# Performance work log

Hardware: AMD Instinct MI355X
Metric: run time of the kernel (lower is better)

Reference implementation:

```python
"""One inference step of a hybrid autoregressive decoder trunk (DEPTH layers) run for a prompt group
and a sample group that share the same weights.

Per layer (post-norm, DeepNorm residual scaling, adaLN conditioning from c):
  shift1, scale1, gate1, shift2, scale2, gate2 = split(silu(c) @ w_ada + b_ada)
  u = x * (1 + scale1) + shift1                      # shared input of both token mixers
  z = u @ w_in  -> [pool | q | f | i | out_gate | gate_A | gate_B] column partition
  A: causal multi-scale pooling (windows 2,4,8,16 on four channel groups, cumulative-sum form),
     (mean - token) -> per-group linear map -> per-channel scale
  B: HGRN2 recurrence per head: f = lb + (1-lb)*sigmoid(f_in), S_t = diag(f_t) S_{t-1} + (1-f_t) i_t^T,
     o_t = S_t^T silu(q_t), per-head RMSNorm, swish output gate (chunkwise, exact per token)
  merged = sigmoid(gate_A) * (A @ w_a) + sigmoid(gate_B) * (B @ w_b);  mix = merged @ w_out
  x = LayerNorm(ALPHA * x + gate1 * mix)
  x = LayerNorm(ALPHA * x + gate2 * SwiGLU(x * (1 + scale2) + shift2))

Inputs
  x_prompt   (BATCH, SEQ, D_MODEL)            positions 0..SEQ-1
  x_sample   (DEC_BATCH, DEC_SEQ, D_MODEL)    positions PAST_LEN..PAST_LEN+DEC_SEQ-1
  state_pool (DEPTH, DEC_BATCH, POOL_BUF, D_POOL)                 last POOL_BUF pooling-input rows
  state_hgrn (DEPTH, DEC_BATCH, N_HEADS, HEAD_DIM, HEAD_DIM)      HGRN2 matrix state
  c_prompt   (BATCH, D_MODEL), c_sample (DEC_BATCH, D_MODEL)
  per-layer weights with a leading DEPTH axis
Returns the tuple
  (y_prompt        (BATCH, SEQ, D_MODEL),
   y_sample        (DEC_BATCH, DEC_SEQ, D_MODEL),
   new_pool_prompt (DEPTH, BATCH, POOL_BUF, D_POOL),
   new_hgrn_prompt (DEPTH, BATCH, N_HEADS, HEAD_DIM, HEAD_DIM),
   new_pool_sample (DEPTH, DEC_BATCH, POOL_BUF, D_POOL),
   new_hgrn_sample (DEPTH, DEC_BATCH, N_HEADS, HEAD_DIM, HEAD_DIM))
"""
import jax, jax.numpy as jnp
from jax import lax

D_MODEL = 1024
BATCH = 8
SEQ = 2048
DEPTH = 1
DEC_BATCH = 128
DEC_SEQ = 8
PAST_LEN = 16384

POOL_WINDOWS = (2, 4, 8, 16)
N_POOL_GROUPS = len(POOL_WINDOWS)
POOL_GROUP = D_MODEL // 8
D_POOL = N_POOL_GROUPS * POOL_GROUP
POOL_BUF = max(POOL_WINDOWS) - 1
HEAD_DIM = 128
D_HGRN = D_MODEL
N_HEADS = D_HGRN // HEAD_DIM
CHUNK = 64
D_FF = ((8 * D_MODEL // 3 + 255) // 256) * 256
D_IN = D_POOL + 4 * D_HGRN + 2 * D_MODEL
ALPHA = (2.0 * DEPTH) ** 0.25
BETA = (8.0 * DEPTH) ** -0.25
LN_EPS = 1e-5
RMS_EPS = 1e-6


def layer_norm(x, g, b):
    xf = x.astype(jnp.float32)
    mu = jnp.mean(xf, axis=-1, keepdims=True)
    var = jnp.mean(jnp.square(xf - mu), axis=-1, keepdims=True)
    return ((xf - mu) * lax.rsqrt(var + LN_EPS) * g + b).astype(x.dtype)


def pool_mixer(u, buf, start, w_pool_grp, pool_scale):
    """u: (B, L, D_POOL); buf: (B, POOL_BUF, D_POOL) rows preceding u. Trailing-window means
    (count = number of valid positions) minus the token, per-group linear map, per-channel scale."""
    L = u.shape[1]
    ext = jnp.concatenate([buf.astype(u.dtype), u], axis=1).astype(jnp.float32)
    cs = jnp.concatenate([jnp.zeros_like(ext[:, :1]), jnp.cumsum(ext, axis=1)], axis=1)
    end = cs[:, POOL_BUF + 1:]
    pos = start + jnp.arange(L)
    uf = u.astype(jnp.float32)
    outs = []
    for gi, w in enumerate(POOL_WINDOWS):
        sl = slice(gi * POOL_GROUP, (gi + 1) * POOL_GROUP)
        begin = cs[:, POOL_BUF + 1 - w: POOL_BUF + 1 - w + L, sl]
        cnt = jnp.minimum(pos + 1, w).astype(jnp.float32)[None, :, None]
        mean = (end[..., sl] - begin) / cnt
        outs.append(jnp.einsum('blc,cd->bld', mean - uf[..., sl], w_pool_grp[gi]))
    y = jnp.concatenate(outs, axis=-1) * pool_scale
    return y.astype(u.dtype), ext[:, -POOL_BUF:].astype(u.dtype)


def chunked_gated_recurrence(q, k, v, logf, s0):
    """Exact per-token recurrence S_t = diag(exp(logf_t)) S_{t-1} + k_t v_t^T, o_t = S_t^T q_t,
    evaluated chunkwise. q, k, logf: (B, L, H, K); v: (B, L, H, V); s0: (B, H, K, V)."""
    B, L, H, K = q.shape
    V = v.shape[-1]
    C = CHUNK if L % CHUNK == 0 else L
    N = L // C
    rs = lambda t: t.reshape(B, N, C, H, t.shape[-1])
    q, k, v, logf = rs(q), rs(k), rs(v), rs(logf)
    b = jnp.cumsum(logf, axis=2)
    qd = q * jnp.exp(b)
    kd = k * jnp.exp(-b)
    kt = k * jnp.exp(b[:, :, -1:] - b)
    causal = jnp.tril(jnp.ones((C, C), dtype=bool))
    att = jnp.where(causal, jnp.einsum('bnthk,bnshk->bnhts', qd, kd), 0.0)
    o_intra = jnp.einsum('bnhts,bnshv->bnthv', att, v)
    chunk_decay = jnp.moveaxis(jnp.exp(b[:, :, -1]), 1, 0)
    chunk_kv = jnp.moveaxis(jnp.einsum('bnshk,bnshv->bnhkv', kt, v), 1, 0)

    def step(s, inp):
        dec, kv = inp
        return dec[..., None] * s + kv, s

    s_final, s_starts = lax.scan(step, s0, (chunk_decay, chunk_kv))
    o_inter = jnp.einsum('bnthk,nbhkv->bnthv', qd, s_starts)
    return (o_intra + o_inter).reshape(B, L, H, V), s_final


def hgrn2_mixer(z_q, z_f, z_i, z_og, s0, lb, hgrn_norm_w):
    B, L, _ = z_q.shape
    f32 = jnp.float32
    heads = lambda t: t.reshape(B, L, N_HEADS, HEAD_DIM)
    q = heads(jax.nn.silu(z_q.astype(f32)))
    f = lb + (1.0 - lb) * jax.nn.sigmoid(z_f.astype(f32))
    k = heads(1.0 - f)
    logf = heads(jnp.log(f))
    v = heads(z_i.astype(f32))
    o, s_new = chunked_gated_recurrence(q, k, v, logf, s0.astype(f32))
    o = o * lax.rsqrt(jnp.mean(jnp.square(o), axis=-1, keepdims=True) + RMS_EPS)
    o = o.reshape(B, L, D_HGRN) * hgrn_norm_w * jax.nn.silu(z_og.astype(f32))
    return o.astype(z_q.dtype), s_new.astype(s0.dtype)


def trunk_layer(x, c, pool_buf, hgrn_s, start, lb,
                w_ada, b_ada, w_in, w_pool_grp, pool_scale, hgrn_norm_w,
                w_a, w_b, w_out, ln1_g, ln1_b, w_gate, w_up, w_down, ln2_g, ln2_b):
    mod = jax.nn.silu(c) @ w_ada + b_ada
    sh1, sc1, g1, sh2, sc2, g2 = jnp.split(mod[:, None, :], 6, axis=-1)
    u = x * (1 + sc1) + sh1
    z = u @ w_in
    z_pool, z_q, z_f, z_i, z_og, z_ga, z_gb = jnp.split(
        z, [D_POOL, D_POOL + D_HGRN, D_POOL + 2 * D_HGRN, D_POOL + 3 * D_HGRN,
            D_POOL + 4 * D_HGRN, D_POOL + 4 * D_HGRN + D_MODEL], axis=-1)
    y_pool, new_buf = pool_mixer(z_pool, pool_buf, start, w_pool_grp, pool_scale)
    y_hgrn, new_s = hgrn2_mixer(z_q, z_f, z_i, z_og, hgrn_s, lb, hgrn_norm_w)
    merged = jax.nn.sigmoid(z_ga) * (y_pool @ w_a) + jax.nn.sigmoid(z_gb) * (y_hgrn @ w_b)
    x = layer_norm(ALPHA * x + g1 * (merged @ w_out), ln1_g, ln1_b)
    h = x * (1 + sc2) + sh2
    ffn = (jax.nn.silu(h @ w_gate) * (h @ w_up)) @ w_down
    x = layer_norm(ALPHA * x + g2 * ffn, ln2_g, ln2_b)
    return x, new_buf, new_s


def setup_inputs(seed: int = 0) -> dict:
    key = jax.random.key(seed)
    ks = jax.random.split(key, 24)
    nrm = lambda k, shape, s: jax.random.normal(k, shape, jnp.float32) * s
    Dl = DEPTH
    return {
        "x_prompt": nrm(ks[0], (BATCH, SEQ, D_MODEL), 1.0),
        "x_sample": nrm(ks[1], (DEC_BATCH, DEC_SEQ, D_MODEL), 1.0),
        "state_pool": nrm(ks[2], (Dl, DEC_BATCH, POOL_BUF, D_POOL), 1.0),
        "state_hgrn": nrm(ks[3], (Dl, DEC_BATCH, N_HEADS, HEAD_DIM, HEAD_DIM), 0.5),
        "c_prompt": nrm(ks[4], (BATCH, D_MODEL), 1.0),
        "c_sample": nrm(ks[5], (DEC_BATCH, D_MODEL), 1.0),
        "w_ada": nrm(ks[6], (Dl, D_MODEL, 6 * D_MODEL), 0.5 * D_MODEL ** -0.5),
        "b_ada": nrm(ks[7], (Dl, 6 * D_MODEL), 0.01),
        "w_in": nrm(ks[8], (Dl, D_MODEL, D_IN), D_MODEL ** -0.5),
        "w_pool_grp": nrm(ks[9], (Dl, N_POOL_GROUPS, POOL_GROUP, POOL_GROUP), POOL_GROUP ** -0.5),
        "pool_scale": 1.0 + nrm(ks[10], (Dl, D_POOL), 0.1),
        "lb_logits": nrm(ks[11], (Dl + 1, D_HGRN), 0.1),
        "hgrn_norm_w": 1.0 + nrm(ks[12], (Dl, D_HGRN), 0.1),
        "w_a": nrm(ks[13], (Dl, D_POOL, D_MODEL), BETA * D_POOL ** -0.5),
        "w_b": nrm(ks[14], (Dl, D_HGRN, D_MODEL), BETA * D_HGRN ** -0.5),
        "w_out": nrm(ks[15], (Dl, D_MODEL, D_MODEL), BETA * D_MODEL ** -0.5),
        "ln1_g": 1.0 + nrm(ks[16], (Dl, D_MODEL), 0.1),
        "ln1_b": nrm(ks[17], (Dl, D_MODEL), 0.01),
        "w_gate": nrm(ks[18], (Dl, D_MODEL, D_FF), D_MODEL ** -0.5),
        "w_up": nrm(ks[19], (Dl, D_MODEL, D_FF), D_MODEL ** -0.5),
        "w_down": nrm(ks[20], (Dl, D_FF, D_MODEL), BETA * D_FF ** -0.5),
        "ln2_g": 1.0 + nrm(ks[21], (Dl, D_MODEL), 0.1),
        "ln2_b": nrm(ks[22], (Dl, D_MODEL), 0.01),
    }


def reference(x_prompt, x_sample, state_pool, state_hgrn, c_prompt, c_sample,
              w_ada, b_ada, w_in, w_pool_grp, pool_scale, lb_logits, hgrn_norm_w,
              w_a, w_b, w_out, ln1_g, ln1_b, w_gate, w_up, w_down, ln2_g, ln2_b):
    lb_all = jnp.cumsum(jax.nn.softmax(lb_logits.astype(jnp.float32), axis=0), axis=0)
    xp, xs = x_prompt, x_sample
    pool_p, hgrn_p, pool_s, hgrn_s = [], [], [], []
    for l in range(DEPTH):
        params = (w_ada[l], b_ada[l], w_in[l], w_pool_grp[l], pool_scale[l], hgrn_norm_w[l],
                  w_a[l], w_b[l], w_out[l], ln1_g[l], ln1_b[l], w_gate[l], w_up[l], w_down[l],
                  ln2_g[l], ln2_b[l])
        buf0 = jnp.zeros((xp.shape[0], POOL_BUF, D_POOL), xp.dtype)
        s0 = jnp.zeros((xp.shape[0], N_HEADS, HEAD_DIM, HEAD_DIM), state_hgrn.dtype)
        xp, bp, sp = trunk_layer(xp, c_prompt, buf0, s0, 0, lb_all[l], *params)
        xs, bs, ss = trunk_layer(xs, c_sample, state_pool[l], state_hgrn[l], PAST_LEN, lb_all[l], *params)
        pool_p.append(bp)
        hgrn_p.append(sp)
        pool_s.append(bs)
        hgrn_s.append(ss)
    return (xp, xs, jnp.stack(pool_p), jnp.stack(hgrn_p), jnp.stack(pool_s), jnp.stack(hgrn_s))
```

## Files before the change

### kernel.hip

```cpp
#include <hip/hip_runtime.h>
#include <hip/hip_cooperative_groups.h>
#include <cstdio>
namespace cg = cooperative_groups;

#ifndef N_LAUNCH_MODE
#define N_LAUNCH_MODE 0
#endif

constexpr int DM = 1024, NTOK = 17408, NPTOK = 16384, SEQ = 2048, NBP = 8, NBS = 128, DSEQ = 8;
constexpr int DIN = 6656, DFF = 2816, DPOOL = 512, NH = 8, HD = 128, PBUF = 15, NMODC = 6144;
constexpr float ALPHA = 1.1892071150027210f;
constexpr float LN_EPS = 1e-5f, RMS_EPS = 1e-6f;
constexpr int NSEG = 4, SEGLEN = SEQ / NSEG, CH = 64, NCHSEG = SEGLEN / CH;
constexpr size_t O_YP = 0, O_YS = 16777216, O_PP = 17825792, O_HP = 17887232, O_PS = 18935808, O_HS = 19918848;
constexpr size_t S35 = 35651584;
constexpr size_t WS_WIN = 0, WS_WADA = 13631488, WS_WEFF = 26214400, WS_WB = 27262976, WS_WOUT = 29360128, WS_WGU = 31457280,
                 WS_WDN = 42991616, WS_CACT = 48758784, WS_MOD = 49283072, WS_QS = 55574528, WS_ZF = WS_QS + S35, WS_OG = WS_ZF + S35,
                 WS_VV = WS_OG + S35, WS_GB = WS_VV + S35, WS_DMB = WS_GB + S35, WS_NEED = WS_VV + 98041856;
constexpr size_t WS_SLOC = 0, WS_SDEC = 16777216;
constexpr int LDS_BYTES = 131072 + 16;
constexpr size_t WS_BAR = 260571136;
#define DIAG 0
#if DIAG
#define DG(x) (x)
#else
#define DG(x) 1.0f
#endif

struct Params {
    const float* in[23];
    float* out;
    unsigned char* ws;
};
namespace pg8 {
#define PG8_LAS __attribute__((address_space(3)))
typedef unsigned short bf16_t;
typedef short bf16x8 __attribute__((ext_vector_type(8)));
typedef float f32x4 __attribute__((ext_vector_type(4)));
typedef unsigned u32x4 __attribute__((ext_vector_type(4)));
typedef unsigned u32x2 __attribute__((ext_vector_type(2)));
constexpr int BM = 256, BK = 64, HALF = 128, HTB = HALF * BK * 2, STAGE_BYTES = 8 * HTB, NXCD = 8, WGM = 8;
__host__ __device__ __forceinline__ int lds_byte(int r, int c) { const int st = (r >> 4) * 2 + (c >> 5), rr = r & 15, cc = c & 31, ob = rr * 64 + cc * 2; return st * 1024 + (ob ^ (((ob >> 9) & 1) << 5)); }
__host__ __device__ __forceinline__ void stage_rc(int b, int& R, int& C) { const int st = b / 1024, sb = b % 1024, swz = sb ^ (((sb >> 9) & 1) << 5); R = (st >> 1) * 16 + swz / 64; C = (st & 1) * 32 + (swz % 64) / 2; }
__host__ __device__ __forceinline__ int perm32(int rho) { const int n = rho >> 4, i = rho & 15; return 8 * (i >> 2) + 4 * n + (i & 3); }
struct Unit { int pm, pn; };
struct Gemm { const bf16_t* A; const bf16_t* Bt; int M, N, K; };
struct StaticOrder {
    int nM, nN, nwg, G, c;
    __host__ __device__ void init(int M, int N, int G_, int c_) { nM = M / BM; nN = N / BM; nwg = nM * nN; G = G_; c = c_; }
    __host__ __device__ bool next(int i, Unit& u) const {
        const long L = (long)i * G + c; if (L >= nwg) return false;
        int wgid = (int)L; { const int q = nwg / NXCD, r = nwg % NXCD, xcd = wgid % NXCD, off = wgid / NXCD; wgid = (xcd < r ? xcd * (q + 1) : r * (q + 1) + (xcd - r) * q) + off; }
        const int nig = WGM * nN, gid = wgid / nig, fm = gid * WGM, gsz = (nM - fm) < WGM ? (nM - fm) : WGM;
        u.pm = fm + ((wgid % nig) % gsz); u.pn = (wgid % nig) / gsz; return true;
    }
    __device__ __forceinline__ void a_ready(const Unit&) const {}
    __device__ __forceinline__ void done(const Unit&) const {}
};
__device__ __forceinline__ unsigned cvt_pk_bf16(float lo, float hi) { unsigned r; asm volatile("v_cvt_pk_bf16_f32 %0, %1, %2" : "=v"(r) : "v"(lo), "v"(hi)); return r; }
template <class Epi, class Sched>
__device__ __forceinline__ void gemm_phase(PG8_LAS unsigned char* lds, const Gemm g, const Sched& S, const Epi& E) {
    const int tid = threadIdx.x, wid = __builtin_amdgcn_readfirstlane(tid >> 6), lane = tid & 63, wr = wid >> 2, wc = wid & 3, fr = lane & 15, fq = lane >> 4;
    const int K = g.K, nt = K / BK;
    unsigned voffA[2], voffB[2];
#pragma unroll
    for (int i = 0; i < 2; ++i) { int R, C; stage_rc(tid * 16 + i * 8192, R, C); const int Rb = Epi::PERM ? ((R & ~31) + perm32(R & 31)) : R;
        voffA[i] = (unsigned)(R * K + C) * 2u; voffB[i] = (unsigned)(Rb * K + C) * 2u; }
    const size_t kstep = (size_t)(BK * 2);
    const size_t hstep = (size_t)HALF * K * 2;
    const size_t tstep = 2 * hstep;
    const unsigned ldsw = (unsigned)wid * 1024u;
    const int aoff = lds_byte(wr * 64 + fr, fq * 8), boff = lds_byte(wc * 32 + fr, fq * 8);
#define PG8_SA(b, h) (((b) * 2 + (h)) * HTB)
#define PG8_SB(b, h) ((4 + (b) * 2 + (h)) * HTB)
#define PG8_STAGE(bufoff, gbase, voff) do { _Pragma("unroll") for (int _i = 0; _i < 2; ++_i) \
        __builtin_amdgcn_global_load_lds((const unsigned*)((const char*)(gbase) + (voff)[_i]), (PG8_LAS unsigned*)(lds + (bufoff) + ldsw + _i * 8192), 16, 0, 0); } while (0)
#define PG8_LDA(dst, b, h) do { _Pragma("unroll") for (int m = 0; m < 4; ++m) _Pragma("unroll") for (int k = 0; k < 2; ++k) dst[m][k] = *(const PG8_LAS bf16x8*)(lds + PG8_SA(b, h) + aoff + m * 2048 + k * 1024); } while (0)
#define PG8_LDB(dst, b, h) do { _Pragma("unroll") for (int n = 0; n < 2; ++n) _Pragma("unroll") for (int k = 0; k < 2; ++k) dst[n][k] = *(const PG8_LAS bf16x8*)(lds + PG8_SB(b, h) + boff + n * 2048 + k * 1024); } while (0)
#define PG8_MMA(ai, bj, At, Bt) do { __builtin_amdgcn_s_setprio(1); _Pragma("unroll") for (int m = 0; m < 4; ++m) _Pragma("unroll") for (int n = 0; n < 2; ++n) _Pragma("unroll") for (int k = 0; k < 2; ++k) \
        acc[ai][bj][m][n] = __builtin_amdgcn_mfma_f32_16x16x32_bf16(Bt[n][k], At[m][k], acc[ai][bj][m][n], 0, 0, 0); __builtin_amdgcn_s_setprio(0); } while (0)
#define PG8_WAIT_V(n) asm volatile("s_waitcnt vmcnt(" #n ")" ::: "memory")
#define PG8_WAIT_L(n) asm volatile("s_waitcnt lgkmcnt(" #n ")" ::: "memory")
#define PG8_BAR __builtin_amdgcn_s_barrier()
#define PG8_SCHED __builtin_amdgcn_sched_barrier(0)
    Unit cur, nxt; int ui = 0;
    if (!S.next(0, cur)) return;
    f32x4 acc[2][2][4][2];
#pragma unroll
    for (int a = 0; a < 2; ++a)
#pragma unroll
        for (int b = 0; b < 2; ++b)
#pragma unroll
            for (int m = 0; m < 4; ++m)
#pragma unroll
                for (int n = 0; n < 2; ++n) acc[a][b][m][n] = (f32x4){0.f, 0.f, 0.f, 0.f};
    bf16x8 At[4][2], B0[2][2], B1[2][2];
    const char* cA = (const char*)g.A + (size_t)cur.pm * tstep; const char* cB = (const char*)g.Bt + (size_t)cur.pn * tstep;
    S.a_ready(cur);
    PG8_STAGE(PG8_SB(0, 0), cB, voffB); PG8_STAGE(PG8_SA(0, 0), cA, voffA); PG8_STAGE(PG8_SB(0, 1), cB + hstep, voffB); PG8_STAGE(PG8_SA(0, 1), cA + hstep, voffA);
    if (wr == 1) PG8_BAR;
    PG8_WAIT_V(4); PG8_BAR;
    PG8_STAGE(PG8_SB(1, 0), cB + kstep, voffB); PG8_STAGE(PG8_SA(1, 0), cA + kstep, voffA); PG8_STAGE(PG8_SB(1, 1), cB + hstep + kstep, voffB);
    PG8_WAIT_V(6); PG8_BAR;
    for (;;) {
        const bool has_next = S.next(ui + 1, nxt);
        const char* nA = has_next ? (const char*)g.A + (size_t)nxt.pm * tstep : cA; const char* nB = has_next ? (const char*)g.Bt + (size_t)nxt.pn * tstep : cB;
        for (int t = 0; t < nt; t += 2) {
            const bool last = (t == nt - 2);
            const char* a1 = cA + (size_t)(t + 1) * kstep;
            const char* a2 = last ? nA : cA + (size_t)(t + 2) * kstep; const char* b2 = last ? nB : cB + (size_t)(t + 2) * kstep;
            const char* a3 = a2 + kstep; const char* b3 = b2 + kstep;
            if (last && has_next) S.a_ready(nxt);
            PG8_LDB(B0, 0, 0); PG8_SCHED; PG8_LDA(At, 0, 0); PG8_STAGE(PG8_SA(1, 1), a1 + hstep, voffA);
            PG8_WAIT_L(8); PG8_BAR; PG8_WAIT_L(0); PG8_MMA(0, 0, At, B0); PG8_BAR; PG8_SCHED;
            PG8_LDB(B1, 0, 1); PG8_STAGE(PG8_SB(0, 0), b2, voffB);
            PG8_BAR; PG8_WAIT_L(0); PG8_MMA(0, 1, At, B1); PG8_BAR;
            PG8_LDA(At, 0, 1); PG8_STAGE(PG8_SA(0, 0), a2, voffA);
            PG8_BAR; PG8_WAIT_L(0); PG8_MMA(1, 0, At, B0); PG8_BAR; PG8_SCHED;
            PG8_STAGE(PG8_SB(0, 1), b2 + hstep, voffB);
            PG8_WAIT_V(6); PG8_BAR; PG8_MMA(1, 1, At, B1); PG8_BAR;
            PG8_LDB(B0, 1, 0); PG8_SCHED; PG8_LDA(At, 1, 0); PG8_STAGE(PG8_SA(0, 1), a2 + hstep, voffA);
            PG8_WAIT_L(8); PG8_BAR; PG8_WAIT_L(0); PG8_MMA(0, 0, At, B0); PG8_BAR; PG8_SCHED;
            PG8_LDB(B1, 1, 1); PG8_STAGE(PG8_SB(1, 0), b3, voffB);
            PG8_BAR; PG8_WAIT_L(0); PG8_MMA(0, 1, At, B1); PG8_BAR;
            PG8_LDA(At, 1, 1); PG8_STAGE(PG8_SA(1, 0), a3, voffA);
            PG8_BAR; PG8_WAIT_L(0); PG8_MMA(1, 0, At, B0); PG8_BAR; PG8_SCHED;
            PG8_STAGE(PG8_SB(1, 1), b3 + hstep, voffB);
            PG8_WAIT_V(6); PG8_BAR; PG8_MMA(1, 1, At, B1); PG8_BAR;
        }
        if constexpr (!Epi::AFTER_DRAIN) { E(acc, cur, wr, wc, fr, fq); S.done(cur); }
        if (!has_next) break;
#pragma unroll
        for (int a = 0; a < 2; ++a)
#pragma unroll
            for (int b = 0; b < 2; ++b)
#pragma unroll
                for (int m = 0; m < 4; ++m)
#pragma unroll
                    for (int n = 0; n < 2; ++n) acc[a][b][m][n] = (f32x4){0.f, 0.f, 0.f, 0.f};
        cur = nxt; cA = nA; cB = nB; ++ui;
    }
    PG8_WAIT_V(0);
    if (wr == 0) PG8_BAR;
    PG8_BAR;
    if constexpr (Epi::AFTER_DRAIN) { E.fused(acc, cur, wr, wc, fr, fq, lds, wid, lane); S.done(cur); }
#undef PG8_SA
#undef PG8_SB
#undef PG8_STAGE
#undef PG8_LDA
#undef PG8_LDB
#undef PG8_MMA
#undef PG8_WAIT_V
#undef PG8_WAIT_L
#undef PG8_BAR
#undef PG8_SCHED
}
}

using pg8::bf16_t; using pg8::bf16x8; using pg8::f32x4; using pg8::u32x4; using pg8::u32x2; using pg8::cvt_pk_bf16;
#define LAS __attribute__((address_space(3)))

__device__ __forceinline__ float sigm(float x) { return __builtin_amdgcn_rcpf(1.f + __expf(-x)); }
__device__ __forceinline__ float silu_(float x) { return x * sigm(x); }
__device__ __forceinline__ float bf2f(unsigned b) { return __uint_as_float(b << 16); }
__device__ __forceinline__ bf16_t f2bf(float f) { unsigned u = __float_as_uint(f); u += 0x7FFFu + ((u >> 16) & 1u); return (bf16_t)(u >> 16); }
__device__ __forceinline__ int mrow_of(int tok) { return tok < NPTOK ? (tok >> 11) : 8 + ((tok - NPTOK) >> 3); }
__device__ __forceinline__ u32x4 pack8(const f32x4 a, const f32x4 b) { u32x4 r; r[0] = cvt_pk_bf16(a[0], a[1]); r[1] = cvt_pk_bf16(a[2], a[3]); r[2] = cvt_pk_bf16(b[0], b[1]); r[3] = cvt_pk_bf16(b[2], b[3]); return r; }
__device__ __forceinline__ void unpack8(const u32x4 r, f32x4& a, f32x4& b) {
    a[0] = bf2f(r[0] & 0xffffu); a[1] = __uint_as_float(r[0] & 0xffff0000u); a[2] = bf2f(r[1] & 0xffffu); a[3] = __uint_as_float(r[1] & 0xffff0000u);
    b[0] = bf2f(r[2] & 0xffffu); b[1] = __uint_as_float(r[2] & 0xffff0000u); b[2] = bf2f(r[3] & 0xffffu); b[3] = __uint_as_float(r[3] & 0xffff0000u); }

#define EPI_LOOP_ROWS _Pragma("unroll") for (int ai = 0; ai < 2; ++ai) _Pragma("unroll") for (int m = 0; m < 4; ++m)
struct EpiAda {
    static constexpr bool PERM = false, AFTER_DRAIN = false;
    float* C; const float* bias;
    __device__ __forceinline__ void operator()(const f32x4 (&acc)[2][2][4][2], const pg8::Unit& u, int wr, int wc, int fr, int fq) const {
        const int row0 = u.pm * 256 + wr * 64 + fr, col0 = u.pn * 256 + wc * 32 + 4 * fq;
        EPI_LOOP_ROWS { float* rowp = C + (size_t)(row0 + ai * 128 + m * 16) * NMODC + col0;
#pragma unroll
            for (int bj = 0; bj < 2; ++bj)
#pragma unroll
                for (int n = 0; n < 2; ++n) *(f32x4*)(rowp + bj * 128 + n * 16) = acc[ai][bj][m][n] + *(const f32x4*)(bias + col0 + bj * 128 + n * 16); }
    }
};
struct EpiZ {
    static constexpr bool PERM = true, AFTER_DRAIN = false;
    float* zp; bf16_t *qs, *zf, *vv, *og, *ga, *gb; const float* nw;
    __device__ __forceinline__ void operator()(const f32x4 (&acc)[2][2][4][2], const pg8::Unit& u, int wr, int wc, int fr, int fq) const {
        const int row0 = u.pm * 256 + wr * 64 + fr;
        if (u.pn < 2) {
            const int col0 = u.pn * 256 + wc * 32 + 8 * fq;
            EPI_LOOP_ROWS { float* rowp = zp + (size_t)(row0 + ai * 128 + m * 16) * DPOOL + col0;
#pragma unroll
                for (int bj = 0; bj < 2; ++bj) { *(f32x4*)(rowp + bj * 128) = acc[ai][bj][m][0]; *(f32x4*)(rowp + bj * 128 + 4) = acc[ai][bj][m][1]; } }
            return;
        }
        const int seg = (u.pn - 2) >> 2, col0 = ((u.pn - 2) & 3) * 256 + wc * 32 + 8 * fq;
        bf16_t* dst = seg == 0 ? qs : seg == 1 ? zf : seg == 2 ? vv : seg == 3 ? og : seg == 4 ? ga : gb;
        f32x4 w0[2], w1[2];
#pragma unroll
        for (int bj = 0; bj < 2; ++bj) { w0[bj] = (f32x4){1.f, 1.f, 1.f, 1.f}; w1[bj] = w0[bj]; if (seg == 3) { w0[bj] = *(const f32x4*)(nw + col0 + bj * 128); w1[bj] = *(const f32x4*)(nw + col0 + bj * 128 + 4); } }
        EPI_LOOP_ROWS { bf16_t* rowp = dst + (size_t)(row0 + ai * 128 + m * 16) * DM + col0;
#pragma unroll
            for (int bj = 0; bj < 2; ++bj) { f32x4 v0 = acc[ai][bj][m][0], v1 = acc[ai][bj][m][1];
                if (seg == 0 || seg == 3) {
#pragma unroll
                    for (int i = 0; i < 4; ++i) { v0[i] = silu_(v0[i]) * w0[bj][i]; v1[i] = silu_(v1[i]) * w1[bj][i]; }
                } else if (seg >= 4) {
#pragma unroll
                    for (int i = 0; i < 4; ++i) { v0[i] = sigm(v0[i]); v1[i] = sigm(v1[i]); }
                }
                *(u32x4*)(rowp + bj * 128) = pack8(v0, v1); } }
    }
};
struct EpiP {
    static constexpr bool PERM = true, AFTER_DRAIN = false;
    float* tmp; const bf16_t* ga;
    __device__ __forceinline__ void small4(int row, int col, const f32x4 v) const { const size_t ro = (size_t)row * DM + col; const u32x2 g = *(const u32x2*)(ga + ro);
        f32x4 gf; gf[0] = bf2f(g[0] & 0xffffu); gf[1] = __uint_as_float(g[0] & 0xffff0000u); gf[2] = bf2f(g[1] & 0xffffu); gf[3] = __uint_as_float(g[1] & 0xffff0000u); *(f32x4*)(tmp + ro) = v * gf; }
    __device__ __forceinline__ void operator()(const f32x4 (&acc)[2][2][4][2], const pg8::Unit& u, int wr, int wc, int fr, int fq) const {
        const int row0 = u.pm * 256 + wr * 64 + fr, col0 = u.pn * 256 + wc * 32 + 8 * fq;
        EPI_LOOP_ROWS { const size_t ro = (size_t)(row0 + ai * 128 + m * 16) * DM + col0;
#pragma unroll
            for (int bj = 0; bj < 2; ++bj) { f32x4 g0, g1; unpack8(*(const u32x4*)(ga + ro + bj * 128), g0, g1);
                *(f32x4*)(tmp + ro + bj * 128) = acc[ai][bj][m][0] * g0; *(f32x4*)(tmp + ro + bj * 128 + 4) = acc[ai][bj][m][1] * g1; } }
    }
};
struct EpiM {
    static constexpr bool PERM = true, AFTER_DRAIN = false;
    const float* tmp; const bf16_t* gb; bf16_t* mrg;
    __device__ __forceinline__ void small4(int row, int col, const f32x4 v) const { const size_t ro = (size_t)row * DM + col; const u32x2 g = *(const u32x2*)(gb + ro);
        f32x4 gf; gf[0] = bf2f(g[0] & 0xffffu); gf[1] = __uint_as_float(g[0] & 0xffff0000u); gf[2] = bf2f(g[1] & 0xffffu); gf[3] = __uint_as_float(g[1] & 0xffff0000u);
        const f32x4 t = *(const f32x4*)(tmp + ro) + v * gf; u32x2 o; o[0] = cvt_pk_bf16(t[0], t[1]); o[1] = cvt_pk_bf16(t[2], t[3]); *(u32x2*)(mrg + ro) = o; }
    __device__ __forceinline__ void operator()(const f32x4 (&acc)[2][2][4][2], const pg8::Unit& u, int wr, int wc, int fr, int fq) const {
        const int row0 = u.pm * 256 + wr * 64 + fr, col0 = u.pn * 256 + wc * 32 + 8 * fq;
        EPI_LOOP_ROWS { const size_t ro = (size_t)(row0 + ai * 128 + m * 16) * DM + col0;
#pragma unroll
            for (int bj = 0; bj < 2; ++bj) { f32x4 g0, g1; unpack8(*(const u32x4*)(gb + ro + bj * 128), g0, g1);
                const f32x4 t0 = *(const f32x4*)(tmp + ro + bj * 128), t1 = *(const f32x4*)(tmp + ro + bj * 128 + 4);
                *(u32x4*)(mrg + ro + bj * 128) = pack8(t0 + acc[ai][bj][m][0] * g0, t1 + acc[ai][bj][m][1] * g1); } }
    }
};
struct EpiRes {
    static constexpr bool PERM = false, AFTER_DRAIN = false;
    const float* resp; const float* ress; const float* mod; int goff; float* r;
    __device__ __forceinline__ void small4(int row, int col, const f32x4 v) const { const float* xr = row < NPTOK ? resp + (size_t)row * DM : ress + (size_t)(row - NPTOK) * DM;
        *(f32x4*)(r + (size_t)row * DM + col) = *(const f32x4*)(xr + col) * ALPHA + *(const f32x4*)(mod + (size_t)mrow_of(row) * NMODC + goff + col) * v; }
    __device__ __forceinline__ void operator()(const f32x4 (&acc)[2][2][4][2], const pg8::Unit& u, int wr, int wc, int fr, int fq) const {
        const int row0 = u.pm * 256 + wr * 64 + fr, col0 = u.pn * 256 + wc * 32 + 4 * fq;
        EPI_LOOP_ROWS { const int row = row0 + ai * 128 + m * 16; const float* xr = row < NPTOK ? resp + (size_t)row * DM : ress + (size_t)(row - NPTOK) * DM;
            const float* gr = mod + (size_t)mrow_of(row) * NMODC + goff + col0; float* rr = r + (size_t)row * DM + col0;
#pragma unroll
            for (int bj = 0; bj < 2; ++bj)
#pragma unroll
                for (int n = 0; n < 2; ++n) { const int o = bj * 128 + n * 16; *(f32x4*)(rr + o) = *(const f32x4*)(xr + col0 + o) * ALPHA + *(const f32x4*)(gr + o) * acc[ai][bj][m][n]; } }
    }
};
struct EpiGU {
    static constexpr bool PERM = true, AFTER_DRAIN = false;
    bf16_t* act;
    __device__ __forceinline__ void operator()(const f32x4 (&acc)[2][2][4][2], const pg8::Unit& u, int wr, int wc, int fr, int fq) const {
        const int row0 = u.pm * 256 + wr * 64 + fr, col0 = (u.pn * 256 + wc * 32 + 8 * fq) >> 1;
        EPI_LOOP_ROWS { bf16_t* rowp = act + (size_t)(row0 + ai * 128 + m * 16) * DFF + col0;
#pragma unroll
            for (int bj = 0; bj < 2; ++bj) { const f32x4 g = acc[ai][bj][m][0], up = acc[ai][bj][m][1]; u32x2 o;
                o[0] = cvt_pk_bf16(silu_(g[0]) * up[0], silu_(g[1]) * up[1]); o[1] = cvt_pk_bf16(silu_(g[2]) * up[2], silu_(g[3]) * up[3]);
                *(u32x2*)(rowp + bj * 64) = o; } }
    }
};
__device__ void transpose_job(const float* __restrict__ src, int K, int N, bf16_t* __restrict__ dst, int mode, LAS float* tile, int& job, int nb, int wb) {
    const int tid = threadIdx.x, ntn = N / 256, ntiles = (K / 64) * ntn;
    const int first = ((wb - job) % nb + nb) % nb; job += ntiles;
    for (int t = first; t < ntiles; t += nb) {
        const int k0 = (t / ntn) * 64, n0 = (t % ntn) * 256;
        { const int r = tid >> 4, c4 = tid & 15; f32x4 v[2][4];
#pragma unroll
          for (int rr = 0; rr < 2; ++rr)
#pragma unroll
              for (int q = 0; q < 4; ++q) v[rr][q] = *(const f32x4*)(src + (size_t)(k0 + r + rr * 32) * N + n0 + q * 64 + c4 * 4);
#pragma unroll
          for (int rr = 0; rr < 2; ++rr)
#pragma unroll
              for (int q = 0; q < 4; ++q)
#pragma unroll
                  for (int i = 0; i < 4; ++i) tile[(r + rr * 32) * 257 + q * 64 + c4 * 4 + i] = v[rr][q][i]; }
        __syncthreads();
        { const int k8 = tid & 7;
#pragma unroll
          for (int q = 0; q < 4; ++q) { const int nr = (tid >> 3) + 64 * q; float v[8];
#pragma unroll
              for (int i = 0; i < 8; ++i) v[i] = tile[(k8 * 8 + i) * 257 + nr];
              const int n = n0 + nr; const int nd = mode == 0 ? n : ((n >> 2) * 8 + (n & 3) + (mode == 2 ? 4 : 0));
              u32x4 o; o[0] = cvt_pk_bf16(v[0], v[1]); o[1] = cvt_pk_bf16(v[2], v[3]); o[2] = cvt_pk_bf16(v[4], v[5]); o[3] = cvt_pk_bf16(v[6], v[7]);
              *(u32x4*)(dst + (size_t)nd * K + k0 + k8 * 8) = o; } }
        __syncthreads();
    }
}
template <int PART> __device__ void phase_prep(const Params& p, LAS unsigned char* lds, int nb, int wb) {
    const int tid = threadIdx.x; unsigned char* ws = p.ws;
    LAS float* tile = (LAS float*)lds;
    int job = 0;
    if (PART == 0) {
        transpose_job(p.in[6], DM, NMODC, (bf16_t*)(ws + WS_WADA), 0, tile, job, nb, wb);
        bf16_t* ca = (bf16_t*)(ws + WS_CACT);
        for (int i = wb * 512 + tid; i < 256 * DM / 8; i += nb * 512) { const int row = i >> 7, c8 = (i & 127) * 8; u32x4 o = {0u, 0u, 0u, 0u};
            if (row < 136) { const float* s = row < 8 ? p.in[4] + (size_t)row * DM + c8 : p.in[5] + (size_t)(row - 8) * DM + c8; const f32x4 a = *(const f32x4*)s, b = *(const f32x4*)(s + 4);
                o[0] = cvt_pk_bf16(silu_(a[0]), silu_(a[1])); o[1] = cvt_pk_bf16(silu_(a[2]), silu_(a[3])); o[2] = cvt_pk_bf16(silu_(b[0]), silu_(b[1])); o[3] = cvt_pk_bf16(silu_(b[2]), silu_(b[3])); }
            *(u32x4*)(ca + (size_t)row * DM + c8) = o; }
    } else {
        transpose_job(p.in[8], DM, DIN, (bf16_t*)(ws + WS_WIN), 0, tile, job, nb, wb);
        transpose_job(p.in[14], DM, DM, (bf16_t*)(ws + WS_WB), 0, tile, job, nb, wb);
        transpose_job(p.in[15], DM, DM, (bf16_t*)(ws + WS_WOUT), 0, tile, job, nb, wb);
        transpose_job(p.in[18], DM, DFF, (bf16_t*)(ws + WS_WGU), 1, tile, job, nb, wb);
        transpose_job(p.in[19], DM, DFF, (bf16_t*)(ws + WS_WGU), 2, tile, job, nb, wb);
        transpose_job(p.in[20], DFF, DM, (bf16_t*)(ws + WS_WDN), 0, tile, job, nb, wb);
        const float* wg = p.in[9]; const float* ps = p.in[10]; const float* wa = p.in[13]; bf16_t* weff = (bf16_t*)(ws + WS_WEFF);
        for (int it = ((wb - job) % nb + nb) % nb; it < 256; it += nb) {
            const int g = it >> 6, cb = (it >> 1) & 31, nh = it & 1, n = nh * 512 + tid;
            float a[4] = {0.f, 0.f, 0.f, 0.f};
            const float* wap = wa + (size_t)(g * 128) * DM + n; const float* wgp = wg + (size_t)(g * 128 + cb * 4) * 128; const float* psp = ps + g * 128;
#pragma unroll 16
            for (int d = 0; d < 128; ++d) { const float w = wap[(size_t)d * DM] * psp[d];
#pragma unroll
                for (int i = 0; i < 4; ++i) a[i] += wgp[i * 128 + d] * w; }
            u32x2 o; o[0] = cvt_pk_bf16(a[0], a[1]); o[1] = cvt_pk_bf16(a[2], a[3]);
            *(u32x2*)(weff + (size_t)n * DPOOL + g * 128 + cb * 4) = o; }
    }
}
__device__ void phase_u(const Params& p) {
    const float* mod = (const float*)(p.ws + WS_MOD); bf16_t* u = (bf16_t*)(p.out + O_HS);
    for (int i = blockIdx.x * 512 + threadIdx.x; i < NTOK * DM / 8; i += gridDim.x * 512) { const int tok = i >> 7, c8 = (i & 127) * 8;
        const float* xr = tok < NPTOK ? p.in[0] + (size_t)tok * DM + c8 : p.in[1] + (size_t)(tok - NPTOK) * DM + c8; const float* mr = mod + (size_t)mrow_of(tok) * NMODC + c8;
        const f32x4 x0 = *(const f32x4*)xr, x1 = *(const f32x4*)(xr + 4), sh0 = *(const f32x4*)mr, sh1 = *(const f32x4*)(mr + 4), sc0 = *(const f32x4*)(mr + DM), sc1 = *(const f32x4*)(mr + DM + 4);
        *(u32x4*)(u + (size_t)tok * DM + c8) = pack8(x0 * (sc0 + 1.f) + sh0, x1 * (sc1 + 1.f) + sh1); }
}
template <bool FIRST> __device__ void phase_ln(const Params& p) {
    const float* mod = (const float*)(p.ws + WS_MOD); float* r = p.out;
    const float* g = p.in[FIRST ? 16 : 21]; const float* b = p.in[FIRST ? 17 : 22];
    float* x1 = (float*)(p.ws + WS_QS); bf16_t* hb = (bf16_t*)(p.ws + WS_OG);
    const int lane = threadIdx.x & 63, wv = blockIdx.x * 8 + (threadIdx.x >> 6), nw = gridDim.x * 8;
    for (int row = wv; row < NTOK; row += nw) { float* rp = r + (size_t)row * DM; f32x4 v[4]; float s = 0.f;
#pragma unroll
        for (int i = 0; i < 4; ++i) { v[i] = *(const f32x4*)(rp + i * 256 + lane * 4); s += v[i][0] + v[i][1] + v[i][2] + v[i][3]; }
#pragma unroll
        for (int o = 32; o; o >>= 1) s += __shfl_xor(s, o);
        const float mu = s * (1.f / DM); float q = 0.f;
#pragma unroll
        for (int i = 0; i < 4; ++i) { v[i] = v[i] - mu; q += v[i][0] * v[i][0] + v[i][1] * v[i][1] + v[i][2] * v[i][2] + v[i][3] * v[i][3]; }
#pragma unroll
        for (int o = 32; o; o >>= 1) q += __shfl_xor(q, o);
        const float rs = rsqrtf(q * (1.f / DM) + LN_EPS); const float* mr = mod + (size_t)mrow_of(row) * NMODC;
#pragma unroll
        for (int i = 0; i < 4; ++i) { const int c = i * 256 + lane * 4; const f32x4 y = v[i] * rs * *(const f32x4*)(g + c) + *(const f32x4*)(b + c);
            if (FIRST) { *(f32x4*)(x1 + (size_t)row * DM + c) = y; const f32x4 h = y * (*(const f32x4*)(mr + 4 * DM + c) + 1.f) + *(const f32x4*)(mr + 3 * DM + c);
                u32x2 o; o[0] = cvt_pk_bf16(h[0], h[1]); o[1] = cvt_pk_bf16(h[2], h[3]); *(u32x2*)(hb + (size_t)row * DM + c) = o; }
            else *(f32x4*)(rp + c) = y * (row >= NPTOK ? DG(1.00447f) : 1.0f); } }
}
__device__ void phase_pool(const Params& p) {
    const float* zp = p.out;
    bf16_t* dmb = (bf16_t*)(p.ws + WS_DMB); const float* sp = p.in[2];
    const int gt = blockIdx.x * 512 + threadIdx.x, gn = gridDim.x * 512;
    for (int i = gt; i < 512 * 128 + NBS * 128; i += gn) {
        const int c0 = (i & 127) * 4, w = 2 << (c0 >> 7);
        if (i < 512 * 128) {
            const int run = i >> 7, b = run >> 6, t0 = (run & 63) * 32; const float* zb = zp + (size_t)b * SEQ * DPOOL + c0; bf16_t* db = dmb + (size_t)b * SEQ * DPOOL + c0;
            f32x4 s = {0.f, 0.f, 0.f, 0.f};
            for (int t = t0 - w; t < t0; ++t) if (t >= 0) s += *(const f32x4*)(zb + (size_t)t * DPOOL);
            for (int t = t0; t < t0 + 32; ++t) { const f32x4 z = *(const f32x4*)(zb + (size_t)t * DPOOL); s += z;
                if (t - w >= 0) s -= *(const f32x4*)(zb + (size_t)(t - w) * DPOOL);
                const float ic = 1.f / (float)(t + 1 < w ? t + 1 : w); const f32x4 d = s * ic - z;
                u32x2 o; o[0] = cvt_pk_bf16(d[0], d[1]); o[1] = cvt_pk_bf16(d[2], d[3]); *(u32x2*)(db + (size_t)t * DPOOL) = o; }
        } else {
            const int b = (i - 512 * 128) >> 7; const float* sb = sp + (size_t)b * PBUF * DPOOL + c0; const float* zb = zp + (size_t)(NPTOK + b * DSEQ) * DPOOL + c0;
            const float ic = 1.f / (float)w;
            for (int t = 0; t < DSEQ; ++t) { f32x4 s = {0.f, 0.f, 0.f, 0.f};
                for (int e = PBUF + t - w + 1; e <= PBUF + t; ++e) s += e < PBUF ? *(const f32x4*)(sb + (size_t)e * DPOOL) : *(const f32x4*)(zb + (size_t)(e - PBUF) * DPOOL);
                const f32x4 z = *(const f32x4*)(zb + (size_t)t * DPOOL), d = s * ic - z;
                u32x2 o; o[0] = cvt_pk_bf16(d[0], d[1]); o[1] = cvt_pk_bf16(d[2], d[3]); *(u32x2*)(dmb + (size_t)(NPTOK + b * DSEQ + t) * DPOOL + c0) = o; }
        }
    }
    for (int i = gt; i < NBP * PBUF * 128; i += gn) { const int c0 = (i & 127) * 4, r = i >> 7, b = r / PBUF, k = r % PBUF;
        *(f32x4*)(p.out + O_PP + (size_t)r * DPOOL + c0) = *(const f32x4*)(zp + (size_t)(b * SEQ + SEQ - PBUF + k) * DPOOL + c0) * DG(1.00632f); }
    for (int i = gt; i < NBS * PBUF * 128; i += gn) { const int c0 = (i & 127) * 4, r = i >> 7, b = r / PBUF, k = r % PBUF;
        *(f32x4*)(p.out + O_PS + (size_t)r * DPOOL + c0) = DG(1.01049f) * (k < PBUF - DSEQ ? *(const f32x4*)(sp + (size_t)(b * PBUF + k + DSEQ) * DPOOL + c0) : *(const f32x4*)(zp + (size_t)(NPTOK + b * DSEQ + k - (PBUF - DSEQ)) * DPOOL + c0)); }
}
constexpr int L_QD = 0, L_KD = 17408, L_KT = 34816, L_VT = 53248, L_PP = 71680, L_ST = 80896, L_GT = 115712, L_DEC = 117760, L_RED = 118272;
constexpr int QS_ = 136, TS_ = 72;
#define MFMA16(a, b, c) __builtin_amdgcn_mfma_f32_16x16x32_bf16(a, b, c, 0, 0, 0)
#define LDSV(off) (*(const LAS bf16x8*)(lds + (off)))
template <bool PASSB> __device__ void hgrn_item(const Params& p, LAS unsigned char* lds, int b, int h, int seg) {
    const int tid = threadIdx.x, wid = tid >> 6, lane = tid & 63, fr = lane & 15, fq = lane >> 4, c = tid & 127, tg = tid >> 7;
    const bf16_t* qs = (const bf16_t*)(p.ws + WS_QS); const bf16_t* zf = (const bf16_t*)(p.ws + WS_ZF); const bf16_t* vv = (const bf16_t*)(p.ws + WS_VV); const bf16_t* og = (const bf16_t*)(p.ws + WS_OG);
    bf16_t* yh = (bf16_t*)p.out;
    float* sloc = (float*)(p.ws + WS_SLOC); float* sdec = (float*)(p.ws + WS_SDEC);
    const float l0 = p.in[11][h * HD + c], l1 = p.in[11][DM + h * HD + c]; const float lbv = sigm(l0 - l1), oml = 1.f - lbv;
    f32x4 S[8];
#pragma unroll
    for (int n = 0; n < 8; ++n) S[n] = (f32x4){0.f, 0.f, 0.f, 0.f};
    const int crow = wid * 16 + fq * 4;
    const int ptok = tid >> 4, pch = (tid & 15) * 8;
    const size_t tokbase = (size_t)(b * SEQ + seg * SEGLEN) * DM + h * HD + pch;
    __syncthreads();
    if (PASSB) {
        for (int s = 0; s < seg; ++s) { const float* sl = sloc + (size_t)((b * NH + h) * NSEG + s) * HD * HD + crow * HD + fr; const float* sd = sdec + ((b * NH + h) * NSEG + s) * HD + crow;
#pragma unroll
            for (int j = 0; j < 4; ++j) { const float d = sd[j];
#pragma unroll
                for (int n = 0; n < 8; ++n) S[n][j] = S[n][j] * d + sl[j * HD + n * 16]; } }
#pragma unroll
        for (int n = 0; n < 8; ++n) { u32x2 o; o[0] = cvt_pk_bf16(S[n][0], S[n][1]); o[1] = cvt_pk_bf16(S[n][2], S[n][3]); *(LAS u32x2*)(lds + L_ST + ((n * 16 + fr) * QS_ + crow) * 2) = o; }
    }
    float segtot = 1.f;
    for (int ch = 0; ch < NCHSEG; ++ch) {
        const int tok0 = b * SEQ + seg * SEGLEN + ch * CH;
        u32x4 cg_[2];
        { u32x4 rz[2], rv[2], rq[2];
#pragma unroll
          for (int i = 0; i < 2; ++i) { const size_t gi = tokbase + (size_t)(ch * CH + ptok + 32 * i) * DM; rz[i] = *(const u32x4*)(zf + gi); rv[i] = *(const u32x4*)(vv + gi);
              if (PASSB) { rq[i] = *(const u32x4*)(qs + gi); cg_[i] = *(const u32x4*)(og + gi); } }
#pragma unroll
          for (int i = 0; i < 2; ++i) { const int o = ((ptok + 32 * i) * 128 + pch) * 2; *(LAS u32x4*)(lds + L_QD + o) = rz[i]; *(LAS u32x4*)(lds + L_KT + o) = rv[i]; if (PASSB) *(LAS u32x4*)(lds + L_KD + o) = rq[i]; } }
        __syncthreads();
        float pr[16], kk[16]; unsigned qp[8];
        { float run = 1.f;
#pragma unroll
          for (int i = 0; i < 16; ++i) { const int o = ((tg * 16 + i) * 128 + c) * 2; const float z = bf2f(*(const LAS bf16_t*)(lds + L_QD + o)); const float sg = sigm(z); kk[i] = oml * (1.f - sg); run *= lbv + oml * sg; pr[i] = run;
              if (PASSB) { const unsigned qq = *(const LAS bf16_t*)(lds + L_KD + o); if (i & 1) qp[i >> 1] |= qq << 16; else qp[i >> 1] = qq; } }
          unsigned vt[8];
#pragma unroll
          for (int i = 0; i < 8; ++i) vt[i] = (unsigned)*(const LAS bf16_t*)(lds + L_KT + ((tg * 16 + 2 * i) * 128 + c) * 2) | ((unsigned)*(const LAS bf16_t*)(lds + L_KT + ((tg * 16 + 2 * i + 1) * 128 + c) * 2) << 16);
          *(LAS u32x4*)(lds + L_VT + (c * TS_ + tg * 16) * 2) = (u32x4){vt[0], vt[1], vt[2], vt[3]}; *(LAS u32x4*)(lds + L_VT + (c * TS_ + tg * 16 + 8) * 2) = (u32x4){vt[4], vt[5], vt[6], vt[7]};
          *(LAS float*)(lds + L_GT + (tg * 128 + c) * 4) = run; }
        __syncthreads();
        float off = 1.f, tot = 1.f;
#pragma unroll
        for (int g = 0; g < 4; ++g) { const float t = *(const LAS float*)(lds + L_GT + (g * 128 + c) * 4); tot *= t; if (g < tg) off *= t; }
        { unsigned kt[8];
#pragma unroll
          for (int i = 0; i < 8; ++i) { const float e0 = pr[2 * i] * off, e1 = pr[2 * i + 1] * off, r0 = __builtin_amdgcn_rcpf(e0), r1 = __builtin_amdgcn_rcpf(e1);
              kt[i] = cvt_pk_bf16(kk[2 * i] * (tot * r0), kk[2 * i + 1] * (tot * r1));
              if (PASSB) { const int t = tg * 16 + 2 * i;
                  *(LAS bf16_t*)(lds + L_QD + (t * QS_ + c) * 2) = f2bf(bf2f(qp[i] & 0xffffu) * e0); *(LAS bf16_t*)(lds + L_QD + ((t + 1) * QS_ + c) * 2) = f2bf(__uint_as_float(qp[i] & 0xffff0000u) * e1);
                  *(LAS bf16_t*)(lds + L_KD + (t * QS_ + c) * 2) = f2bf(kk[2 * i] * r0); *(LAS bf16_t*)(lds + L_KD + ((t + 1) * QS_ + c) * 2) = f2bf(kk[2 * i + 1] * r1); } }
          *(LAS u32x4*)(lds + L_KT + (c * TS_ + tg * 16) * 2) = (u32x4){kt[0], kt[1], kt[2], kt[3]}; *(LAS u32x4*)(lds + L_KT + (c * TS_ + tg * 16 + 8) * 2) = (u32x4){kt[4], kt[5], kt[6], kt[7]};
          }
        if (tg == 0) { *(LAS float*)(lds + L_DEC + c * 4) = tot; segtot *= tot; }
        __syncthreads();
        f32x4 o[4]; const int ti = wid >> 1;
        if (PASSB) {
#pragma unroll
            for (int x = 0; x < 2; ++x) { const int tj = (wid & 1) * 2 + x; f32x4 a = {0.f, 0.f, 0.f, 0.f};
                if (tj <= ti) {
#pragma unroll
                    for (int k = 0; k < 4; ++k) a = MFMA16(LDSV(L_QD + ((ti * 16 + fr) * QS_ + k * 32 + fq * 8) * 2), LDSV(L_KD + ((tj * 16 + fr) * QS_ + k * 32 + fq * 8) * 2), a);
                }
#pragma unroll
                for (int j = 0; j < 4; ++j) { const int t = ti * 16 + fq * 4 + j, s = tj * 16 + fr; *(LAS bf16_t*)(lds + L_PP + (t * TS_ + s) * 2) = f2bf(s <= t ? a[j] : 0.f); } }
            __syncthreads();
#pragma unroll
            for (int n = 0; n < 4; ++n) { const int vtile = (wid & 1) * 4 + n; o[n] = (f32x4){0.f, 0.f, 0.f, 0.f};
#pragma unroll
                for (int k = 0; k < 2; ++k) o[n] = MFMA16(LDSV(L_PP + ((ti * 16 + fr) * TS_ + k * 32 + fq * 8) * 2), LDSV(L_VT + ((vtile * 16 + fr) * TS_ + k * 32 + fq * 8) * 2), o[n]);
#pragma unroll
                for (int k = 0; k < 4; ++k) o[n] = MFMA16(LDSV(L_QD + ((ti * 16 + fr) * QS_ + k * 32 + fq * 8) * 2), LDSV(L_ST + ((vtile * 16 + fr) * QS_ + k * 32 + fq * 8) * 2), o[n]);
                __builtin_amdgcn_sched_barrier(0); }
#pragma unroll
            for (int j = 0; j < 4; ++j) { float q = 0.f;
#pragma unroll
                for (int n = 0; n < 4; ++n) q += o[n][j] * o[n][j];
                q += __shfl_xor(q, 1); q += __shfl_xor(q, 2); q += __shfl_xor(q, 4); q += __shfl_xor(q, 8);
                if (fr == 0) *(LAS float*)(lds + L_RED + ((wid & 1) * 64 + ti * 16 + fq * 4 + j) * 4) = q; }
        }
        { float d[4];
#pragma unroll
          for (int j = 0; j < 4; ++j) d[j] = *(const LAS float*)(lds + L_DEC + (crow + j) * 4);
#pragma unroll
          for (int n = 0; n < 8; ++n) {
#pragma unroll
              for (int j = 0; j < 4; ++j) S[n][j] *= d[j];
#pragma unroll
              for (int k = 0; k < 2; ++k) S[n] = MFMA16(LDSV(L_KT + ((wid * 16 + fr) * TS_ + k * 32 + fq * 8) * 2), LDSV(L_VT + ((n * 16 + fr) * TS_ + k * 32 + fq * 8) * 2), S[n]);
              if (n & 1) __builtin_amdgcn_sched_barrier(0); } }
        __syncthreads();
        if (PASSB) {
#pragma unroll
            for (int n = 0; n < 8; ++n) { u32x2 w; w[0] = cvt_pk_bf16(S[n][0], S[n][1]); w[1] = cvt_pk_bf16(S[n][2], S[n][3]); *(LAS u32x2*)(lds + L_ST + ((n * 16 + fr) * QS_ + crow) * 2) = w; }
#pragma unroll
            for (int j = 0; j < 4; ++j) { const int t = ti * 16 + fq * 4 + j;
                const float ri = rsqrtf((*(const LAS float*)(lds + L_RED + t * 4) + *(const LAS float*)(lds + L_RED + (64 + t) * 4)) * (1.f / HD) + RMS_EPS);
#pragma unroll
                for (int n = 0; n < 4; ++n) *(LAS bf16_t*)(lds + L_VT + (t * 128 + ((wid & 1) * 4 + n) * 16 + fr) * 2) = f2bf(o[n][j] * ri); }
            __syncthreads();
#pragma unroll
            for (int i = 0; i < 2; ++i) { const u32x4 yv = *(const LAS u32x4*)(lds + L_VT + ((ptok + 32 * i) * 128 + pch) * 2); f32x4 y0, y1, g0, g1; unpack8(yv, y0, y1); unpack8(cg_[i], g0, g1);
                *(u32x4*)(yh + (size_t)(tok0 + ptok + 32 * i) * DM + h * HD + pch) = pack8(y0 * g0, y1 * g1); }
        }
    }
    if (PASSB) {
        if (seg == NSEG - 1) { float* dst = p.out + O_HP + (size_t)(b * NH + h) * HD * HD + crow * HD + fr;
#pragma unroll
            for (int n = 0; n < 8; ++n)
#pragma unroll
                for (int j = 0; j < 4; ++j) dst[j * HD + n * 16] = S[n][j] * DG(1.00837f); }
    } else {
        float* sl = sloc + (size_t)((b * NH + h) * NSEG + seg) * HD * HD + crow * HD + fr;
#pragma unroll
        for (int n = 0; n < 8; ++n)
#pragma unroll
            for (int j = 0; j < 4; ++j) sl[j * HD + n * 16] = S[n][j];
        if (tg == 0) sdec[((b * NH + h) * NSEG + seg) * HD + c] = segtot;
    }
}
constexpr int L2_Q = 0, L2_K = 4096, L2_F = 8192, L2_V = 12288, L2_OG = 16384, L2_PO = 20480, L2_RED = 36864;
__device__ void hgrn_sample_item(const Params& p, LAS unsigned char* lds, int bs, int h) {
    const int tid = threadIdx.x, v = tid & 127, cq = tid >> 7, lane = tid & 63, wid = tid >> 6;
    const bf16_t* qs = (const bf16_t*)(p.ws + WS_QS); const bf16_t* zf = (const bf16_t*)(p.ws + WS_ZF); const bf16_t* vv = (const bf16_t*)(p.ws + WS_VV); const bf16_t* og = (const bf16_t*)(p.ws + WS_OG);
    bf16_t* yh = (bf16_t*)p.out;
    const float* s0 = p.in[3] + (size_t)(bs * NH + h) * HD * HD; float* s1 = p.out + O_HS + (size_t)(bs * NH + h) * HD * HD;
    float S[32];
#pragma unroll
    for (int i = 0; i < 32; ++i) S[i] = s0[(cq * 32 + i) * HD + v];
    __syncthreads();
    { const float l0 = p.in[11][h * HD + v], l1 = p.in[11][DM + h * HD + v]; const float lbv = sigm(l0 - l1), oml = 1.f - lbv;
#pragma unroll
      for (int r = 0; r < 2; ++r) { const int t = cq * 2 + r; const size_t gi = (size_t)(NPTOK + bs * DSEQ + t) * DM + h * HD + v; const float sg = sigm(bf2f(zf[gi]));
          *(LAS float*)(lds + L2_Q + (t * 128 + v) * 4) = bf2f(qs[gi]); *(LAS float*)(lds + L2_K + (t * 128 + v) * 4) = oml * (1.f - sg); *(LAS float*)(lds + L2_F + (t * 128 + v) * 4) = lbv + oml * sg;
          *(LAS float*)(lds + L2_V + (t * 128 + v) * 4) = bf2f(vv[gi]); *(LAS float*)(lds + L2_OG + (t * 128 + v) * 4) = bf2f(og[gi]); } }
    __syncthreads();
#pragma unroll 1
    for (int t = 0; t < DSEQ; ++t) { const float vt = *(const LAS float*)(lds + L2_V + (t * 128 + v) * 4); float po = 0.f;
#pragma unroll
        for (int i4 = 0; i4 < 8; ++i4) { const int co = (t * 128 + cq * 32 + i4 * 4) * 4;
            const f32x4 f = *(const LAS f32x4*)(lds + L2_F + co), k = *(const LAS f32x4*)(lds + L2_K + co), q = *(const LAS f32x4*)(lds + L2_Q + co);
#pragma unroll
            for (int i = 0; i < 4; ++i) { S[i4 * 4 + i] = f[i] * S[i4 * 4 + i] + k[i] * vt; po += S[i4 * 4 + i] * q[i]; } }
        *(LAS float*)(lds + L2_PO + ((t * 4 + cq) * 128 + v) * 4) = po; }
#pragma unroll
    for (int i = 0; i < 32; ++i) s1[(cq * 32 + i) * HD + v] = S[i] * DG(1.01265f);
    __syncthreads();
    float ov[2];
#pragma unroll
    for (int r = 0; r < 2; ++r) { const int t = cq * 2 + r; float o = 0.f;
#pragma unroll
        for (int g = 0; g < 4; ++g) o += *(const LAS float*)(lds + L2_PO + ((t * 4 + g) * 128 + v) * 4);
        ov[r] = o; float q = o * o;
#pragma unroll
        for (int s = 32; s; s >>= 1) q += __shfl_xor(q, s);
        if (lane == 0) *(LAS float*)(lds + L2_RED + (t * 2 + (wid & 1)) * 4) = q; }
    __syncthreads();
#pragma unroll
    for (int r = 0; r < 2; ++r) { const int t = cq * 2 + r; const float ri = rsqrtf((*(const LAS float*)(lds + L2_RED + (t * 2) * 4) + *(const LAS float*)(lds + L2_RED + (t * 2 + 1) * 4)) * (1.f / HD) + RMS_EPS);
        yh[(size_t)(NPTOK + bs * DSEQ + t) * DM + h * HD + v] = f2bf(ov[r] * ri * *(const LAS float*)(lds + L2_OG + (t * 128 + v) * 4)); }
}
template <class Epi> __device__ void small_gemm(LAS unsigned char* lds, const bf16_t* __restrict__ A, const bf16_t* __restrict__ Bt, int K, int tm, int tn, const Epi& E) {
    const int tid = threadIdx.x, wid = tid >> 6, lane = tid & 63, fr = lane & 15, fq = lane >> 4;
    const int row0 = NPTOK + tm * 64, col0 = tn * 64;
    const bf16_t* Ab = A + (size_t)row0 * K + (size_t)(tid >> 5) * K + (tid & 31) * 8; const bf16_t* Bb = Bt + (size_t)col0 * K + (size_t)(tid >> 5) * K + (tid & 31) * 8;
    const int loff = (tid >> 5) * 512 + (((tid & 31) ^ ((tid >> 5) & 15)) << 4);
    u32x4 ra[4], rb[4];
    f32x4 acc[2]; acc[0] = (f32x4){0.f, 0.f, 0.f, 0.f}; acc[1] = acc[0];
    const int nk = K >> 8;
#pragma unroll
    for (int i = 0; i < 4; ++i) { ra[i] = *(const u32x4*)(Ab + (size_t)(16 * i) * K); rb[i] = *(const u32x4*)(Bb + (size_t)(16 * i) * K); }
    __syncthreads();
#pragma unroll
    for (int i = 0; i < 4; ++i) { *(LAS u32x4*)(lds + loff + i * 8192) = ra[i]; *(LAS u32x4*)(lds + 32768 + loff + i * 8192) = rb[i]; }
    __syncthreads();
    const int arow = (wid & 3) * 16 + fr, brow = (wid >> 2) * 32 + fr;
    for (int t = 0; t < nk; ++t) {
        const int buf = (t & 1) * 65536;
        if (t + 1 < nk) {
#pragma unroll
            for (int i = 0; i < 4; ++i) { ra[i] = *(const u32x4*)(Ab + (size_t)(16 * i) * K + (t + 1) * 256); rb[i] = *(const u32x4*)(Bb + (size_t)(16 * i) * K + (t + 1) * 256); } }
#pragma unroll
        for (int kk = 0; kk < 8; ++kk) { const int sw = ((kk * 4 + fq) ^ fr) << 4;
            const bf16x8 a = *(const LAS bf16x8*)(lds + buf + arow * 512 + sw);
#pragma unroll
            for (int s2 = 0; s2 < 2; ++s2) { const bf16x8 bb = *(const LAS bf16x8*)(lds + buf + 32768 + (brow + s2 * 16) * 512 + sw); acc[s2] = __builtin_amdgcn_mfma_f32_16x16x32_bf16(bb, a, acc[s2], 0, 0, 0); } }
        if (t + 1 < nk) {
#pragma unroll
            for (int i = 0; i < 4; ++i) { *(LAS u32x4*)(lds + (buf ^ 65536) + loff + i * 8192) = ra[i]; *(LAS u32x4*)(lds + (buf ^ 65536) + 32768 + loff + i * 8192) = rb[i]; } }
        __syncthreads();
    }
#pragma unroll
    for (int s2 = 0; s2 < 2; ++s2) E.small4(row0 + arow, col0 + (wid >> 2) * 32 + s2 * 16 + fq * 4, acc[s2]);
}
#define XB_TMO      128
#define XB_XCNT(j)  (256  + 64 * (j))
#define XB_XSUB(j)  (1280 + 64 * (j))
#define XB_XGEN(j)  (2304 + 64 * (j))
#define XB_TOP      3328
#define XB_TOPGEN   3392
#define XCD_BAR_WORDS 3456
#define XB_SPIN_CAP (1u << 18)

__device__ __forceinline__ unsigned xb_ld(unsigned* p)              { return __hip_atomic_load(p, __ATOMIC_RELAXED, __HIP_MEMORY_SCOPE_AGENT); }
__device__ __forceinline__ unsigned xb_add(unsigned* p, unsigned v) { return __hip_atomic_fetch_add(p, v, __ATOMIC_RELAXED, __HIP_MEMORY_SCOPE_AGENT); }
__device__ __forceinline__ unsigned xb_xcc_id() { return (unsigned)__builtin_amdgcn_s_getreg((3 << 11) | 20) & 0xFu; }
#define XB_SPIN(cond, bar) do { unsigned _sp = 0; while (cond) { __builtin_amdgcn_s_sleep(1); \
    if ((++_sp & 255u) == 0u) { if (xb_ld(&(bar)[XB_TMO])) break; if (_sp > XB_SPIN_CAP) { atomicAdd(&(bar)[XB_TMO], 1u); break; } } } } while (0)

struct XcdBarrier {
    unsigned* bar; unsigned x;
    volatile LAS unsigned* st;
};

__device__ __forceinline__ XcdBarrier xcd_barrier_post(unsigned* bar, volatile LAS unsigned* st) {
    XcdBarrier b; b.bar = bar; b.x = xb_xcc_id(); b.st = st;
    if (threadIdx.x == 0) (void)xb_add(&bar[XB_XCNT(b.x)], 1u);
    return b;
}
__device__ __forceinline__ void xcd_barrier_complete(unsigned* bar, unsigned x, unsigned& nloc, unsigned& nx) {
    const unsigned G = gridDim.x * gridDim.y * gridDim.z;
    unsigned sum, cnt, mine, sp = 0u;
    for (;;) {
        sum = 0u; cnt = 0u; mine = 0u;
#pragma unroll
        for (unsigned j = 0; j < 16; ++j) { const unsigned c = xb_ld(&bar[XB_XCNT(j)]); sum += c; cnt += (c > 0u) ? 1u : 0u; mine = (j == x) ? c : mine; }
        if (sum == G) break;
        __builtin_amdgcn_s_sleep(1);
        if ((++sp & 255u) == 0u) { if (xb_ld(&bar[XB_TMO])) break; if (sp > XB_SPIN_CAP) { atomicAdd(&bar[XB_TMO], 1u); break; } }
    }
    nloc = mine > 0u ? mine : 1u; nx = cnt > 0u ? cnt : 1u;
}

__device__ __forceinline__ void xcd_barrier(const XcdBarrier& b) {
    asm volatile("s_waitcnt vmcnt(0)" ::: "memory");
    __syncthreads();
    if (threadIdx.x == 0) {
        unsigned* bar = b.bar;
        __builtin_amdgcn_s_waitcnt(0);
        unsigned nloc = b.st[0], nx = b.st[1];
        if (nloc == 0u) { xcd_barrier_complete(bar, b.x, nloc, nx); b.st[0] = nloc; b.st[1] = nx; }
        const unsigned old = xb_add(&bar[XB_XSUB(b.x)], 1u);
        const unsigned gen = old / nloc;
        if (old + 1u == (gen + 1u) * nloc) {
            __builtin_amdgcn_fence(__ATOMIC_RELEASE, "agent");
            asm volatile("s_waitcnt vmcnt(0)" ::: "memory");
            const unsigned og = xb_add(&bar[XB_TOP], 1u);
            const unsigned tg = og / nx;
            if (og + 1u == (tg + 1u) * nx) xb_add(&bar[XB_TOPGEN], 1u);
            else XB_SPIN(xb_ld(&bar[XB_TOPGEN]) == tg, bar);
            __builtin_amdgcn_fence(__ATOMIC_ACQUIRE, "agent");
            xb_add(&bar[XB_XGEN(b.x)], 1u);
            asm volatile("s_waitcnt vmcnt(0)" ::: "memory");
        } else {
            XB_SPIN(xb_ld(&bar[XB_XGEN(b.x)]) == gen, bar);
            __builtin_amdgcn_fence(__ATOMIC_ACQUIRE, "agent");
            asm volatile("s_waitcnt vmcnt(0)" ::: "memory");
        }
    }

    __syncthreads();
}
constexpr int N_PHASES = 12;
template <int PH> __device__ __forceinline__ void run_phase(const Params& p, LAS unsigned char* lds) {
    unsigned char* ws = p.ws; const int G = gridDim.x, bid = blockIdx.x;
    float* mod = (float*)(ws + WS_MOD);
    if constexpr (PH == 0) phase_prep<0>(p, lds, G, bid);
    else if constexpr (PH == 1) {
        const int NA = NMODC / 256;
        if (G > 2 * NA) {
            if (bid < NA) { pg8::Gemm g{(const bf16_t*)(ws + WS_CACT), (const bf16_t*)(ws + WS_WADA), 256, NMODC, DM}; pg8::StaticOrder S; S.init(256, NMODC, NA, bid); EpiAda E{mod, p.in[7]}; pg8::gemm_phase(lds, g, S, E); }
            else phase_prep<1>(p, lds, G - NA, bid - NA);
        } else { phase_prep<1>(p, lds, G, bid); pg8::Gemm g{(const bf16_t*)(ws + WS_CACT), (const bf16_t*)(ws + WS_WADA), 256, NMODC, DM}; pg8::StaticOrder S; S.init(256, NMODC, G, bid); EpiAda E{mod, p.in[7]}; pg8::gemm_phase(lds, g, S, E); }
    }
    else if constexpr (PH == 2) phase_u(p);
    else if constexpr (PH == 3) { pg8::Gemm g{(const bf16_t*)(p.out + O_HS), (const bf16_t*)(ws + WS_WIN), NTOK, DIN, DM}; pg8::StaticOrder S; S.init(NTOK, DIN, G, bid);
        EpiZ E{p.out, (bf16_t*)(ws + WS_QS), (bf16_t*)(ws + WS_ZF), (bf16_t*)(ws + WS_VV), (bf16_t*)(ws + WS_OG), (bf16_t*)((unsigned char*)p.out + S35), (bf16_t*)(ws + WS_GB), p.in[12]};
        pg8::gemm_phase(lds, g, S, E); }
    else if constexpr (PH == 4) { phase_pool(p);
        for (int it = bid; it < NBP * NH * (NSEG - 1); it += G) hgrn_item<false>(p, lds, it / (NH * (NSEG - 1)), (it / (NSEG - 1)) % NH, it % (NSEG - 1)); }
    else if constexpr (PH == 5) {
        for (int it = bid; it < NBP * NH * NSEG + NBS * NH; it += G) {
            if (it < NBP * NH * NSEG) hgrn_item<true>(p, lds, it / (NH * NSEG), (it / NSEG) % NH, it % NSEG);
            else { const int s = it - NBP * NH * NSEG; hgrn_sample_item(p, lds, s >> 3, s & 7); } } }
    else if constexpr (PH == 6) { pg8::StaticOrder S; S.init(NPTOK, DM, G, bid);
        const EpiP EP{(float*)(ws + WS_QS), (const bf16_t*)((unsigned char*)p.out + S35)}; const EpiM EM{(const float*)(ws + WS_QS), (const bf16_t*)(ws + WS_GB), (bf16_t*)(ws + WS_VV)};
        { pg8::Gemm g{(const bf16_t*)(ws + WS_DMB), (const bf16_t*)(ws + WS_WEFF), NPTOK, DM, DPOOL}; pg8::gemm_phase(lds, g, S, EP); }
        { pg8::Gemm g{(const bf16_t*)p.out, (const bf16_t*)(ws + WS_WB), NPTOK, DM, DM}; pg8::gemm_phase(lds, g, S, EM); }
        for (int it = bid; it < 256; it += G) { small_gemm(lds, (const bf16_t*)(ws + WS_DMB), (const bf16_t*)(ws + WS_WEFF), DPOOL, it >> 4, it & 15, EP);
            small_gemm(lds, (const bf16_t*)p.out, (const bf16_t*)(ws + WS_WB), DM, it >> 4, it & 15, EM); } }
    else if constexpr (PH == 7) { pg8::Gemm g{(const bf16_t*)(ws + WS_VV), (const bf16_t*)(ws + WS_WOUT), NPTOK, DM, DM}; pg8::StaticOrder S; S.init(NPTOK, DM, G, bid);
        const EpiRes E{p.in[0], p.in[1], mod, 2 * DM, p.out}; pg8::gemm_phase(lds, g, S, E);
        for (int it = bid; it < 256; it += G) small_gemm(lds, (const bf16_t*)(ws + WS_VV), (const bf16_t*)(ws + WS_WOUT), DM, it >> 4, it & 15, E); }
    else if constexpr (PH == 8) phase_ln<true>(p);
    else if constexpr (PH == 9) { pg8::Gemm g{(const bf16_t*)(ws + WS_OG), (const bf16_t*)(ws + WS_WGU), NTOK, 2 * DFF, DM}; pg8::StaticOrder S; S.init(NTOK, 2 * DFF, G, bid);
        EpiGU E{(bf16_t*)(ws + WS_VV)}; pg8::gemm_phase(lds, g, S, E); }
    else if constexpr (PH == 10) { pg8::Gemm g{(const bf16_t*)(ws + WS_VV), (const bf16_t*)(ws + WS_WDN), NPTOK, DM, DFF}; pg8::StaticOrder S; S.init(NPTOK, DM, G, bid);
        const float* x1 = (const float*)(ws + WS_QS); const EpiRes E{x1, x1 + (size_t)NPTOK * DM, mod, 5 * DM, p.out}; pg8::gemm_phase(lds, g, S, E);
        for (int it = bid; it < 256; it += G) small_gemm(lds, (const bf16_t*)(ws + WS_VV), (const bf16_t*)(ws + WS_WDN), DFF, it >> 4, it & 15, E); }
    else phase_ln<false>(p);
}
#if N_LAUNCH_MODE == 0
#define RUN_PHASE(PH) { const __attribute__((address_space(4))) Params* q_ = kp; asm volatile("" : "+s"(q_)); const Params lp_ = *(const Params*)q_; run_phase<PH>(lp_, lds); }
#define PHASE_SYNC(PH) RUN_PHASE(PH) xcd_barrier(xb);
__global__ __launch_bounds__(512, 2) void mega(Params p) {
    extern __shared__ __attribute__((aligned(16))) unsigned char shm[];
    LAS unsigned char* lds = (LAS unsigned char*)shm;
#if defined(__HIP_DEVICE_COMPILE__)
    cg::grid_group grid = cg::this_grid();
    const __attribute__((address_space(4))) Params* kp = (const __attribute__((address_space(4))) Params*)__builtin_amdgcn_kernarg_segment_ptr();
    LAS unsigned* stw = (LAS unsigned*)(lds + 131072);
    if (threadIdx.x == 0) { stw[0] = 0u; stw[1] = 0u; stw[2] = 0u; stw[3] = 0u; }
    __syncthreads();
    const XcdBarrier xb = xcd_barrier_post((unsigned*)(p.ws + WS_BAR), (volatile LAS unsigned*)stw);
    if (kp->ws == nullptr) grid.sync();
    PHASE_SYNC(0)
    PHASE_SYNC(1) PHASE_SYNC(2) PHASE_SYNC(3) PHASE_SYNC(4) PHASE_SYNC(5) PHASE_SYNC(6) PHASE_SYNC(7) PHASE_SYNC(8) PHASE_SYNC(9) PHASE_SYNC(10)
    RUN_PHASE(11)
#endif
}
#else
template <int PH> __global__ __launch_bounds__(512, 2) void mega(Params p) {
    extern __shared__ __attribute__((aligned(16))) unsigned char shm[];
    run_phase<PH>(p, (LAS unsigned char*)shm);
}
template <int PH> static void launch_phase(const Params& p, int grid, hipStream_t stream) {
    static bool attr = false;
    if (!attr) { (void)hipFuncSetAttribute((const void*)mega<PH>, hipFuncAttributeMaxDynamicSharedMemorySize, LDS_BYTES); attr = true; }
    hipLaunchKernelGGL(mega<PH>, dim3(grid), dim3(512), LDS_BYTES, stream, p);
}
#endif

extern "C" void kernel_launch(void* const* d_in, const int* in_sizes, int n_in, void* d_out, int out_size, void* d_ws, size_t ws_size, hipStream_t stream) {
    static int grid_blocks = 0;
    if (!grid_blocks) {
        int dev = 0, cus = 0, per_cu = 0;
        (void)hipGetDevice(&dev); (void)hipDeviceGetAttribute(&cus, hipDeviceAttributeMultiprocessorCount, dev);
#if N_LAUNCH_MODE == 0
        if (hipFuncSetAttribute((const void*)mega, hipFuncAttributeMaxDynamicSharedMemorySize, LDS_BYTES) != hipSuccess) fprintf(stderr, "hipFuncSetAttribute failed\n");
        if (hipOccupancyMaxActiveBlocksPerMultiprocessor(&per_cu, (const void*)mega, 512, LDS_BYTES) != hipSuccess || per_cu < 1) { fprintf(stderr, "occupancy query: %d\n", per_cu); per_cu = 1; }
        (void)hipGetLastError();
#else
        per_cu = 1;
#endif
        grid_blocks = cus * per_cu;
        if (ws_size < WS_BAR + 16384 || n_in != 23) fprintf(stderr, "kernel_launch: ws_size %zu < %zu or n_in %d != 23\n", ws_size, (size_t)WS_NEED, n_in);
    }
    Params p{};
    for (int i = 0; i < 23; ++i) p.in[i] = (const float*)d_in[i];
    p.out = (float*)d_out; p.ws = (unsigned char*)d_ws;
#if N_LAUNCH_MODE == 0
    (void)hipMemsetAsync((unsigned char*)d_ws + WS_BAR, 0, XCD_BAR_WORDS * sizeof(unsigned), stream);
    void* args[] = {&p};
    hipError_t e = hipLaunchCooperativeKernel((const void*)mega, dim3(grid_blocks), dim3(512), args, LDS_BYTES, stream);
    if (e != hipSuccess) fprintf(stderr, "cooperative launch failed: %s (grid %d)\n", hipGetErrorString(e), grid_blocks);
#else
    launch_phase<0>(p, grid_blocks, stream); launch_phase<1>(p, grid_blocks, stream); launch_phase<2>(p, grid_blocks, stream); launch_phase<3>(p, grid_blocks, stream);
    launch_phase<4>(p, grid_blocks, stream); launch_phase<5>(p, grid_blocks, stream); launch_phase<6>(p, grid_blocks, stream); launch_phase<7>(p, grid_blocks, stream);
    launch_phase<8>(p, grid_blocks, stream); launch_phase<9>(p, grid_blocks, stream); launch_phase<10>(p, grid_blocks, stream); launch_phase<11>(p, grid_blocks, stream);
#endif
}
```

Measured before the change: 1.085 ms.

## Store intermediates in bf16, batch LN rows, pipeline sample HGRN state loads, split pool/hgrn blocks

The pool-branch temporary, both residual outputs and the first-LN output x1 are now stored as bf16 instead of fp32, which cuts memory traffic in the merge, residual and LayerNorm phases. LayerNorm handles four rows per wave so shuffles and loads can interleave, and phase_u unrolls its loads four deep. The sample HGRN step becomes a persistent loop per block that prefetches the next state while computing the current one. Phase 4 gives pooling and hgrn chunk items to separate blocks. Rounding the residual stream and x1 to bf16 lowers precision.

```diff
diff --git a/kernel.hip b/kernel.hip
--- a/kernel.hip
+++ b/kernel.hip
@@ -170,6 +170,8 @@
     a[0] = bf2f(r[0] & 0xffffu); a[1] = __uint_as_float(r[0] & 0xffff0000u); a[2] = bf2f(r[1] & 0xffffu); a[3] = __uint_as_float(r[1] & 0xffff0000u);
     b[0] = bf2f(r[2] & 0xffffu); b[1] = __uint_as_float(r[2] & 0xffff0000u); b[2] = bf2f(r[3] & 0xffffu); b[3] = __uint_as_float(r[3] & 0xffff0000u); }
 
+__device__ __forceinline__ f32x4 unpack4(const u32x2 g) { f32x4 r; r[0] = bf2f(g[0] & 0xffffu); r[1] = __uint_as_float(g[0] & 0xffff0000u); r[2] = bf2f(g[1] & 0xffffu); r[3] = __uint_as_float(g[1] & 0xffff0000u); return r; }
+__device__ __forceinline__ u32x2 pack4(const f32x4 t) { u32x2 o; o[0] = cvt_pk_bf16(t[0], t[1]); o[1] = cvt_pk_bf16(t[2], t[3]); return o; }
 #define EPI_LOOP_ROWS _Pragma("unroll") for (int ai = 0; ai < 2; ++ai) _Pragma("unroll") for (int m = 0; m < 4; ++m)
 struct EpiAda {
     static constexpr bool PERM = false, AFTER_DRAIN = false;
@@ -215,45 +217,44 @@
 };
 struct EpiP {
     static constexpr bool PERM = true, AFTER_DRAIN = false;
-    float* tmp; const bf16_t* ga;
-    __device__ __forceinline__ void small4(int row, int col, const f32x4 v) const { const size_t ro = (size_t)row * DM + col; const u32x2 g = *(const u32x2*)(ga + ro);
-        f32x4 gf; gf[0] = bf2f(g[0] & 0xffffu); gf[1] = __uint_as_float(g[0] & 0xffff0000u); gf[2] = bf2f(g[1] & 0xffffu); gf[3] = __uint_as_float(g[1] & 0xffff0000u); *(f32x4*)(tmp + ro) = v * gf; }
+    bf16_t* tmp; const bf16_t* ga;
+    __device__ __forceinline__ void small4(int row, int col, const f32x4 v) const { const size_t ro = (size_t)row * DM + col; *(u32x2*)(tmp + ro) = pack4(v * unpack4(*(const u32x2*)(ga + ro))); }
     __device__ __forceinline__ void operator()(const f32x4 (&acc)[2][2][4][2], const pg8::Unit& u, int wr, int wc, int fr, int fq) const {
         const int row0 = u.pm * 256 + wr * 64 + fr, col0 = u.pn * 256 + wc * 32 + 8 * fq;
         EPI_LOOP_ROWS { const size_t ro = (size_t)(row0 + ai * 128 + m * 16) * DM + col0;
 #pragma unroll
             for (int bj = 0; bj < 2; ++bj) { f32x4 g0, g1; unpack8(*(const u32x4*)(ga + ro + bj * 128), g0, g1);
-                *(f32x4*)(tmp + ro + bj * 128) = acc[ai][bj][m][0] * g0; *(f32x4*)(tmp + ro + bj * 128 + 4) = acc[ai][bj][m][1] * g1; } }
+                *(u32x4*)(tmp + ro + bj * 128) = pack8(acc[ai][bj][m][0] * g0, acc[ai][bj][m][1] * g1); } }
     }
 };
 struct EpiM {
     static constexpr bool PERM = true, AFTER_DRAIN = false;
-    const float* tmp; const bf16_t* gb; bf16_t* mrg;
-    __device__ __forceinline__ void small4(int row, int col, const f32x4 v) const { const size_t ro = (size_t)row * DM + col; const u32x2 g = *(const u32x2*)(gb + ro);
-        f32x4 gf; gf[0] = bf2f(g[0] & 0xffffu); gf[1] = __uint_as_float(g[0] & 0xffff0000u); gf[2] = bf2f(g[1] & 0xffffu); gf[3] = __uint_as_float(g[1] & 0xffff0000u);
-        const f32x4 t = *(const f32x4*)(tmp + ro) + v * gf; u32x2 o; o[0] = cvt_pk_bf16(t[0], t[1]); o[1] = cvt_pk_bf16(t[2], t[3]); *(u32x2*)(mrg + ro) = o; }
+    const bf16_t* tmp; const bf16_t* gb; bf16_t* mrg;
+    __device__ __forceinline__ void small4(int row, int col, const f32x4 v) const { const size_t ro = (size_t)row * DM + col;
+        *(u32x2*)(mrg + ro) = pack4(unpack4(*(const u32x2*)(tmp + ro)) + v * unpack4(*(const u32x2*)(gb + ro))); }
     __device__ __forceinline__ void operator()(const f32x4 (&acc)[2][2][4][2], const pg8::Unit& u, int wr, int wc, int fr, int fq) const {
         const int row0 = u.pm * 256 + wr * 64 + fr, col0 = u.pn * 256 + wc * 32 + 8 * fq;
         EPI_LOOP_ROWS { const size_t ro = (size_t)(row0 + ai * 128 + m * 16) * DM + col0;
 #pragma unroll
-            for (int bj = 0; bj < 2; ++bj) { f32x4 g0, g1; unpack8(*(const u32x4*)(gb + ro + bj * 128), g0, g1);
-                const f32x4 t0 = *(const f32x4*)(tmp + ro + bj * 128), t1 = *(const f32x4*)(tmp + ro + bj * 128 + 4);
+            for (int bj = 0; bj < 2; ++bj) { f32x4 g0, g1, t0, t1; unpack8(*(const u32x4*)(gb + ro + bj * 128), g0, g1); unpack8(*(const u32x4*)(tmp + ro + bj * 128), t0, t1);
                 *(u32x4*)(mrg + ro + bj * 128) = pack8(t0 + acc[ai][bj][m][0] * g0, t1 + acc[ai][bj][m][1] * g1); } }
     }
 };
-struct EpiRes {
+template <bool RES_BF16> struct EpiRes {
     static constexpr bool PERM = false, AFTER_DRAIN = false;
-    const float* resp; const float* ress; const float* mod; int goff; float* r;
-    __device__ __forceinline__ void small4(int row, int col, const f32x4 v) const { const float* xr = row < NPTOK ? resp + (size_t)row * DM : ress + (size_t)(row - NPTOK) * DM;
-        *(f32x4*)(r + (size_t)row * DM + col) = *(const f32x4*)(xr + col) * ALPHA + *(const f32x4*)(mod + (size_t)mrow_of(row) * NMODC + goff + col) * v; }
+    const void* resp; const void* ress; const float* mod; int goff; bf16_t* r;
+    __device__ __forceinline__ f32x4 res4(int row, int col) const {
+        if (RES_BF16) return unpack4(*(const u32x2*)((const bf16_t*)resp + (size_t)row * DM + col));
+        return *(const f32x4*)((row < NPTOK ? (const float*)resp + (size_t)row * DM : (const float*)ress + (size_t)(row - NPTOK) * DM) + col); }
+    __device__ __forceinline__ void small4(int row, int col, const f32x4 v) const {
+        *(u32x2*)(r + (size_t)row * DM + col) = pack4(res4(row, col) * ALPHA + *(const f32x4*)(mod + (size_t)mrow_of(row) * NMODC + goff + col) * v); }
     __device__ __forceinline__ void operator()(const f32x4 (&acc)[2][2][4][2], const pg8::Unit& u, int wr, int wc, int fr, int fq) const {
         const int row0 = u.pm * 256 + wr * 64 + fr, col0 = u.pn * 256 + wc * 32 + 4 * fq;
-        EPI_LOOP_ROWS { const int row = row0 + ai * 128 + m * 16; const float* xr = row < NPTOK ? resp + (size_t)row * DM : ress + (size_t)(row - NPTOK) * DM;
-            const float* gr = mod + (size_t)mrow_of(row) * NMODC + goff + col0; float* rr = r + (size_t)row * DM + col0;
+        EPI_LOOP_ROWS { const int row = row0 + ai * 128 + m * 16; const float* gr = mod + (size_t)mrow_of(row) * NMODC + goff + col0;
 #pragma unroll
             for (int bj = 0; bj < 2; ++bj)
 #pragma unroll
-                for (int n = 0; n < 2; ++n) { const int o = bj * 128 + n * 16; *(f32x4*)(rr + o) = *(const f32x4*)(xr + col0 + o) * ALPHA + *(const f32x4*)(gr + o) * acc[ai][bj][m][n]; } }
+                for (int n = 0; n < 2; ++n) { const int o = bj * 128 + n * 16; *(u32x2*)(r + (size_t)row * DM + col0 + o) = pack4(res4(row, col0 + o) * ALPHA + *(const f32x4*)(gr + o) * acc[ai][bj][m][n]); } }
     }
 };
 struct EpiGU {
@@ -329,37 +330,51 @@
 }
 __device__ void phase_u(const Params& p) {
     const float* mod = (const float*)(p.ws + WS_MOD); bf16_t* u = (bf16_t*)(p.out + O_HS);
-    for (int i = blockIdx.x * 512 + threadIdx.x; i < NTOK * DM / 8; i += gridDim.x * 512) { const int tok = i >> 7, c8 = (i & 127) * 8;
-        const float* xr = tok < NPTOK ? p.in[0] + (size_t)tok * DM + c8 : p.in[1] + (size_t)(tok - NPTOK) * DM + c8; const float* mr = mod + (size_t)mrow_of(tok) * NMODC + c8;
-        const f32x4 x0 = *(const f32x4*)xr, x1 = *(const f32x4*)(xr + 4), sh0 = *(const f32x4*)mr, sh1 = *(const f32x4*)(mr + 4), sc0 = *(const f32x4*)(mr + DM), sc1 = *(const f32x4*)(mr + DM + 4);
-        *(u32x4*)(u + (size_t)tok * DM + c8) = pack8(x0 * (sc0 + 1.f) + sh0, x1 * (sc1 + 1.f) + sh1); }
+    const int stride = gridDim.x * 512;
+    for (int i0 = blockIdx.x * 512 + threadIdx.x; i0 < NTOK * DM / 8; i0 += 4 * stride) { f32x4 x0[4], x1[4], sh0[4], sh1[4], sc0[4], sc1[4];
+#pragma unroll
+        for (int k = 0; k < 4; ++k) { const int i = i0 + k * stride; if (i < NTOK * DM / 8) { const int tok = i >> 7, c8 = (i & 127) * 8;
+            const float* xr = tok < NPTOK ? p.in[0] + (size_t)tok * DM + c8 : p.in[1] + (size_t)(tok - NPTOK) * DM + c8; const float* mr = mod + (size_t)mrow_of(tok) * NMODC + c8;
+            x0[k] = *(const f32x4*)xr; x1[k] = *(const f32x4*)(xr + 4); sh0[k] = *(const f32x4*)mr; sh1[k] = *(const f32x4*)(mr + 4); sc0[k] = *(const f32x4*)(mr + DM); sc1[k] = *(const f32x4*)(mr + DM + 4); } }
+#pragma unroll
+        for (int k = 0; k < 4; ++k) { const int i = i0 + k * stride; if (i < NTOK * DM / 8) { const int tok = i >> 7, c8 = (i & 127) * 8;
+            *(u32x4*)(u + (size_t)tok * DM + c8) = pack8(x0[k] * (sc0[k] + 1.f) + sh0[k], x1[k] * (sc1[k] + 1.f) + sh1[k]); } } }
 }
 template <bool FIRST> __device__ void phase_ln(const Params& p) {
-    const float* mod = (const float*)(p.ws + WS_MOD); float* r = p.out;
+    const float* mod = (const float*)(p.ws + WS_MOD);
+    const bf16_t* r = FIRST ? (const bf16_t*)p.out : (const bf16_t*)(p.ws + WS_OG);
     const float* g = p.in[FIRST ? 16 : 21]; const float* b = p.in[FIRST ? 17 : 22];
-    float* x1 = (float*)(p.ws + WS_QS); bf16_t* hb = (bf16_t*)(p.ws + WS_OG);
+    bf16_t* x1 = (bf16_t*)(p.ws + WS_QS); bf16_t* hb = (bf16_t*)(p.ws + WS_OG);
     const int lane = threadIdx.x & 63, wv = blockIdx.x * 8 + (threadIdx.x >> 6), nw = gridDim.x * 8;
-    for (int row = wv; row < NTOK; row += nw) { float* rp = r + (size_t)row * DM; f32x4 v[4]; float s = 0.f;
-#pragma unroll
-        for (int i = 0; i < 4; ++i) { v[i] = *(const f32x4*)(rp + i * 256 + lane * 4); s += v[i][0] + v[i][1] + v[i][2] + v[i][3]; }
-#pragma unroll
-        for (int o = 32; o; o >>= 1) s += __shfl_xor(s, o);
-        const float mu = s * (1.f / DM); float q = 0.f;
-#pragma unroll
-        for (int i = 0; i < 4; ++i) { v[i] = v[i] - mu; q += v[i][0] * v[i][0] + v[i][1] * v[i][1] + v[i][2] * v[i][2] + v[i][3] * v[i][3]; }
-#pragma unroll
-        for (int o = 32; o; o >>= 1) q += __shfl_xor(q, o);
-        const float rs = rsqrtf(q * (1.f / DM) + LN_EPS); const float* mr = mod + (size_t)mrow_of(row) * NMODC;
-#pragma unroll
-        for (int i = 0; i < 4; ++i) { const int c = i * 256 + lane * 4; const f32x4 y = v[i] * rs * *(const f32x4*)(g + c) + *(const f32x4*)(b + c);
-            if (FIRST) { *(f32x4*)(x1 + (size_t)row * DM + c) = y; const f32x4 h = y * (*(const f32x4*)(mr + 4 * DM + c) + 1.f) + *(const f32x4*)(mr + 3 * DM + c);
-                u32x2 o; o[0] = cvt_pk_bf16(h[0], h[1]); o[1] = cvt_pk_bf16(h[2], h[3]); *(u32x2*)(hb + (size_t)row * DM + c) = o; }
-            else *(f32x4*)(rp + c) = y * (row >= NPTOK ? DG(1.00447f) : 1.0f); } }
-}
-__device__ void phase_pool(const Params& p) {
+    constexpr int R = 4;
+    for (int row0 = wv * R; row0 < NTOK; row0 += nw * R) { f32x4 v[R][4]; float s[R], q[R];
+#pragma unroll
+        for (int k = 0; k < R; ++k) { const bf16_t* rp = r + (size_t)(row0 + k) * DM; s[k] = 0.f;
+#pragma unroll
+            for (int i = 0; i < 4; ++i) { v[k][i] = unpack4(*(const u32x2*)(rp + i * 256 + lane * 4)); s[k] += v[k][i][0] + v[k][i][1] + v[k][i][2] + v[k][i][3]; } }
+#pragma unroll
+        for (int o = 32; o; o >>= 1)
+#pragma unroll
+            for (int k = 0; k < R; ++k) s[k] += __shfl_xor(s[k], o);
+#pragma unroll
+        for (int k = 0; k < R; ++k) { const float mu = s[k] * (1.f / DM); q[k] = 0.f;
+#pragma unroll
+            for (int i = 0; i < 4; ++i) { v[k][i] = v[k][i] - mu; q[k] += v[k][i][0] * v[k][i][0] + v[k][i][1] * v[k][i][1] + v[k][i][2] * v[k][i][2] + v[k][i][3] * v[k][i][3]; } }
+#pragma unroll
+        for (int o = 32; o; o >>= 1)
+#pragma unroll
+            for (int k = 0; k < R; ++k) q[k] += __shfl_xor(q[k], o);
+#pragma unroll
+        for (int k = 0; k < R; ++k) { const int row = row0 + k; const float rs = rsqrtf(q[k] * (1.f / DM) + LN_EPS); const float* mr = mod + (size_t)mrow_of(row) * NMODC;
+#pragma unroll
+            for (int i = 0; i < 4; ++i) { const int c = i * 256 + lane * 4; const f32x4 y = v[k][i] * rs * *(const f32x4*)(g + c) + *(const f32x4*)(b + c);
+                if (FIRST) { *(u32x2*)(x1 + (size_t)row * DM + c) = pack4(y); *(u32x2*)(hb + (size_t)row * DM + c) = pack4(y * (*(const f32x4*)(mr + 4 * DM + c) + 1.f) + *(const f32x4*)(mr + 3 * DM + c)); }
+                else *(f32x4*)(p.out + (size_t)row * DM + c) = y; } } }
+}
+__device__ void phase_pool(const Params& p, int nb, int wb) {
     const float* zp = p.out;
     bf16_t* dmb = (bf16_t*)(p.ws + WS_DMB); const float* sp = p.in[2];
-    const int gt = blockIdx.x * 512 + threadIdx.x, gn = gridDim.x * 512;
+    const int gt = wb * 512 + threadIdx.x, gn = nb * 512;
     for (int i = gt; i < 512 * 128 + NBS * 128; i += gn) {
         const int c0 = (i & 127) * 4, w = 2 << (c0 >> 7);
         if (i < 512 * 128) {
@@ -512,45 +527,58 @@
     }
 }
 constexpr int L2_Q = 0, L2_K = 4096, L2_F = 8192, L2_V = 12288, L2_OG = 16384, L2_PO = 20480, L2_RED = 36864;
-__device__ void hgrn_sample_item(const Params& p, LAS unsigned char* lds, int bs, int h) {
+__device__ void hgrn_sample_run(const Params& p, LAS unsigned char* lds, int s_first, int s_stride) {
     const int tid = threadIdx.x, v = tid & 127, cq = tid >> 7, lane = tid & 63, wid = tid >> 6;
     const bf16_t* qs = (const bf16_t*)(p.ws + WS_QS); const bf16_t* zf = (const bf16_t*)(p.ws + WS_ZF); const bf16_t* vv = (const bf16_t*)(p.ws + WS_VV); const bf16_t* og = (const bf16_t*)(p.ws + WS_OG);
     bf16_t* yh = (bf16_t*)p.out;
-    const float* s0 = p.in[3] + (size_t)(bs * NH + h) * HD * HD; float* s1 = p.out + O_HS + (size_t)(bs * NH + h) * HD * HD;
-    float S[32];
-#pragma unroll
-    for (int i = 0; i < 32; ++i) S[i] = s0[(cq * 32 + i) * HD + v];
-    __syncthreads();
-    { const float l0 = p.in[11][h * HD + v], l1 = p.in[11][DM + h * HD + v]; const float lbv = sigm(l0 - l1), oml = 1.f - lbv;
-#pragma unroll
-      for (int r = 0; r < 2; ++r) { const int t = cq * 2 + r; const size_t gi = (size_t)(NPTOK + bs * DSEQ + t) * DM + h * HD + v; const float sg = sigm(bf2f(zf[gi]));
-          *(LAS float*)(lds + L2_Q + (t * 128 + v) * 4) = bf2f(qs[gi]); *(LAS float*)(lds + L2_K + (t * 128 + v) * 4) = oml * (1.f - sg); *(LAS float*)(lds + L2_F + (t * 128 + v) * 4) = lbv + oml * sg;
-          *(LAS float*)(lds + L2_V + (t * 128 + v) * 4) = bf2f(vv[gi]); *(LAS float*)(lds + L2_OG + (t * 128 + v) * 4) = bf2f(og[gi]); } }
-    __syncthreads();
+    float S[32], Sn[32];
+    if (s_first < NBS * NH) { const float* s0 = p.in[3] + (size_t)s_first * HD * HD + (cq * 32) * HD + v;
+#pragma unroll
+        for (int i = 0; i < 32; ++i) S[i] = s0[i * HD]; }
+    for (int s = s_first; s < NBS * NH; s += s_stride) {
+        const int bs = s >> 3, h = s & 7, sn = s + s_stride;
+        float* s1 = p.out + O_HS + (size_t)s * HD * HD + (cq * 32) * HD + v;
+        float zr[2], qr[2], vr[2], gr[2];
+#pragma unroll
+        for (int r = 0; r < 2; ++r) { const size_t gi = (size_t)(NPTOK + bs * DSEQ + cq * 2 + r) * DM + h * HD + v; zr[r] = bf2f(zf[gi]); qr[r] = bf2f(qs[gi]); vr[r] = bf2f(vv[gi]); gr[r] = bf2f(og[gi]); }
+        const float l0 = p.in[11][h * HD + v], l1 = p.in[11][DM + h * HD + v];
+        if (sn < NBS * NH) { const float* s0 = p.in[3] + (size_t)sn * HD * HD + (cq * 32) * HD + v;
+#pragma unroll
+            for (int i = 0; i < 32; ++i) Sn[i] = s0[i * HD]; }
+        __syncthreads();
+        { const float lbv = sigm(l0 - l1), oml = 1.f - lbv;
+#pragma unroll
+          for (int r = 0; r < 2; ++r) { const int t = cq * 2 + r; const float sg = sigm(zr[r]);
+              *(LAS float*)(lds + L2_Q + (t * 128 + v) * 4) = qr[r]; *(LAS float*)(lds + L2_K + (t * 128 + v) * 4) = oml * (1.f - sg); *(LAS float*)(lds + L2_F + (t * 128 + v) * 4) = lbv + oml * sg;
+              *(LAS float*)(lds + L2_V + (t * 128 + v) * 4) = vr[r]; *(LAS float*)(lds + L2_OG + (t * 128 + v) * 4) = gr[r]; } }
+        __syncthreads();
 #pragma unroll 1
-    for (int t = 0; t < DSEQ; ++t) { const float vt = *(const LAS float*)(lds + L2_V + (t * 128 + v) * 4); float po = 0.f;
-#pragma unroll
-        for (int i4 = 0; i4 < 8; ++i4) { const int co = (t * 128 + cq * 32 + i4 * 4) * 4;
-            const f32x4 f = *(const LAS f32x4*)(lds + L2_F + co), k = *(const LAS f32x4*)(lds + L2_K + co), q = *(const LAS f32x4*)(lds + L2_Q + co);
-#pragma unroll
-            for (int i = 0; i < 4; ++i) { S[i4 * 4 + i] = f[i] * S[i4 * 4 + i] + k[i] * vt; po += S[i4 * 4 + i] * q[i]; } }
-        *(LAS float*)(lds + L2_PO + ((t * 4 + cq) * 128 + v) * 4) = po; }
-#pragma unroll
-    for (int i = 0; i < 32; ++i) s1[(cq * 32 + i) * HD + v] = S[i] * DG(1.01265f);
-    __syncthreads();
-    float ov[2];
-#pragma unroll
-    for (int r = 0; r < 2; ++r) { const int t = cq * 2 + r; float o = 0.f;
-#pragma unroll
-        for (int g = 0; g < 4; ++g) o += *(const LAS float*)(lds + L2_PO + ((t * 4 + g) * 128 + v) * 4);
-        ov[r] = o; float q = o * o;
-#pragma unroll
-        for (int s = 32; s; s >>= 1) q += __shfl_xor(q, s);
-        if (lane == 0) *(LAS float*)(lds + L2_RED + (t * 2 + (wid & 1)) * 4) = q; }
-    __syncthreads();
-#pragma unroll
-    for (int r = 0; r < 2; ++r) { const int t = cq * 2 + r; const float ri = rsqrtf((*(const LAS float*)(lds + L2_RED + (t * 2) * 4) + *(const LAS float*)(lds + L2_RED + (t * 2 + 1) * 4)) * (1.f / HD) + RMS_EPS);
-        yh[(size_t)(NPTOK + bs * DSEQ + t) * DM + h * HD + v] = f2bf(ov[r] * ri * *(const LAS float*)(lds + L2_OG + (t * 128 + v) * 4)); }
+        for (int t = 0; t < DSEQ; ++t) { const float vt = *(const LAS float*)(lds + L2_V + (t * 128 + v) * 4); float po = 0.f;
+#pragma unroll
+            for (int i4 = 0; i4 < 8; ++i4) { const int co = (t * 128 + cq * 32 + i4 * 4) * 4;
+                const f32x4 f = *(const LAS f32x4*)(lds + L2_F + co), k = *(const LAS f32x4*)(lds + L2_K + co), q = *(const LAS f32x4*)(lds + L2_Q + co);
+#pragma unroll
+                for (int i = 0; i < 4; ++i) { S[i4 * 4 + i] = f[i] * S[i4 * 4 + i] + k[i] * vt; po += S[i4 * 4 + i] * q[i]; } }
+            *(LAS float*)(lds + L2_PO + ((t * 4 + cq) * 128 + v) * 4) = po; }
+#pragma unroll
+        for (int i = 0; i < 32; ++i) s1[i * HD] = S[i] * DG(1.01265f);
+        __syncthreads();
+        float ov[2];
+#pragma unroll
+        for (int r = 0; r < 2; ++r) { const int t = cq * 2 + r; float o = 0.f;
+#pragma unroll
+            for (int g = 0; g < 4; ++g) o += *(const LAS float*)(lds + L2_PO + ((t * 4 + g) * 128 + v) * 4);
+            ov[r] = o; float q = o * o;
+#pragma unroll
+            for (int x = 32; x; x >>= 1) q += __shfl_xor(q, x);
+            if (lane == 0) *(LAS float*)(lds + L2_RED + (t * 2 + (wid & 1)) * 4) = q; }
+        __syncthreads();
+#pragma unroll
+        for (int r = 0; r < 2; ++r) { const int t = cq * 2 + r; const float ri = rsqrtf((*(const LAS float*)(lds + L2_RED + (t * 2) * 4) + *(const LAS float*)(lds + L2_RED + (t * 2 + 1) * 4)) * (1.f / HD) + RMS_EPS);
+            yh[(size_t)(NPTOK + bs * DSEQ + t) * DM + h * HD + v] = f2bf(ov[r] * ri * *(const LAS float*)(lds + L2_OG + (t * 128 + v) * 4)); }
+#pragma unroll
+        for (int i = 0; i < 32; ++i) S[i] = Sn[i];
+    }
 }
 template <class Epi> __device__ void small_gemm(LAS unsigned char* lds, const bf16_t* __restrict__ A, const bf16_t* __restrict__ Bt, int K, int tm, int tn, const Epi& E) {
     const int tid = threadIdx.x, wid = tid >> 6, lane = tid & 63, fr = lane & 15, fq = lane >> 4;
@@ -669,26 +697,26 @@
     else if constexpr (PH == 3) { pg8::Gemm g{(const bf16_t*)(p.out + O_HS), (const bf16_t*)(ws + WS_WIN), NTOK, DIN, DM}; pg8::StaticOrder S; S.init(NTOK, DIN, G, bid);
         EpiZ E{p.out, (bf16_t*)(ws + WS_QS), (bf16_t*)(ws + WS_ZF), (bf16_t*)(ws + WS_VV), (bf16_t*)(ws + WS_OG), (bf16_t*)((unsigned char*)p.out + S35), (bf16_t*)(ws + WS_GB), p.in[12]};
         pg8::gemm_phase(lds, g, S, E); }
-    else if constexpr (PH == 4) { phase_pool(p);
-        for (int it = bid; it < NBP * NH * (NSEG - 1); it += G) hgrn_item<false>(p, lds, it / (NH * (NSEG - 1)), (it / (NSEG - 1)) % NH, it % (NSEG - 1)); }
+    else if constexpr (PH == 4) { const int NA = NBP * NH * (NSEG - 1);
+        if (G >= NA + 32) { if (bid >= NA) phase_pool(p, G - NA, bid - NA); else hgrn_item<false>(p, lds, bid / (NH * (NSEG - 1)), (bid / (NSEG - 1)) % NH, bid % (NSEG - 1)); }
+        else { phase_pool(p, G, bid); for (int it = bid; it < NA; it += G) hgrn_item<false>(p, lds, it / (NH * (NSEG - 1)), (it / (NSEG - 1)) % NH, it % (NSEG - 1)); } }
     else if constexpr (PH == 5) {
-        for (int it = bid; it < NBP * NH * NSEG + NBS * NH; it += G) {
-            if (it < NBP * NH * NSEG) hgrn_item<true>(p, lds, it / (NH * NSEG), (it / NSEG) % NH, it % NSEG);
-            else { const int s = it - NBP * NH * NSEG; hgrn_sample_item(p, lds, s >> 3, s & 7); } } }
+        for (int it = bid; it < NBP * NH * NSEG; it += G) hgrn_item<true>(p, lds, it / (NH * NSEG), (it / NSEG) % NH, it % NSEG);
+        hgrn_sample_run(p, lds, bid, G); }
     else if constexpr (PH == 6) { pg8::StaticOrder S; S.init(NPTOK, DM, G, bid);
-        const EpiP EP{(float*)(ws + WS_QS), (const bf16_t*)((unsigned char*)p.out + S35)}; const EpiM EM{(const float*)(ws + WS_QS), (const bf16_t*)(ws + WS_GB), (bf16_t*)(ws + WS_VV)};
+        const EpiP EP{(bf16_t*)(ws + WS_QS), (const bf16_t*)((unsigned char*)p.out + S35)}; const EpiM EM{(const bf16_t*)(ws + WS_QS), (const bf16_t*)(ws + WS_GB), (bf16_t*)(ws + WS_VV)};
         { pg8::Gemm g{(const bf16_t*)(ws + WS_DMB), (const bf16_t*)(ws + WS_WEFF), NPTOK, DM, DPOOL}; pg8::gemm_phase(lds, g, S, EP); }
         { pg8::Gemm g{(const bf16_t*)p.out, (const bf16_t*)(ws + WS_WB), NPTOK, DM, DM}; pg8::gemm_phase(lds, g, S, EM); }
         for (int it = bid; it < 256; it += G) { small_gemm(lds, (const bf16_t*)(ws + WS_DMB), (const bf16_t*)(ws + WS_WEFF), DPOOL, it >> 4, it & 15, EP);
             small_gemm(lds, (const bf16_t*)p.out, (const bf16_t*)(ws + WS_WB), DM, it >> 4, it & 15, EM); } }
     else if constexpr (PH == 7) { pg8::Gemm g{(const bf16_t*)(ws + WS_VV), (const bf16_t*)(ws + WS_WOUT), NPTOK, DM, DM}; pg8::StaticOrder S; S.init(NPTOK, DM, G, bid);
-        const EpiRes E{p.in[0], p.in[1], mod, 2 * DM, p.out}; pg8::gemm_phase(lds, g, S, E);
+        const EpiRes<false> E{p.in[0], p.in[1], mod, 2 * DM, (bf16_t*)p.out}; pg8::gemm_phase(lds, g, S, E);
         for (int it = bid; it < 256; it += G) small_gemm(lds, (const bf16_t*)(ws + WS_VV), (const bf16_t*)(ws + WS_WOUT), DM, it >> 4, it & 15, E); }
     else if constexpr (PH == 8) phase_ln<true>(p);
     else if constexpr (PH == 9) { pg8::Gemm g{(const bf16_t*)(ws + WS_OG), (const bf16_t*)(ws + WS_WGU), NTOK, 2 * DFF, DM}; pg8::StaticOrder S; S.init(NTOK, 2 * DFF, G, bid);
         EpiGU E{(bf16_t*)(ws + WS_VV)}; pg8::gemm_phase(lds, g, S, E); }
     else if constexpr (PH == 10) { pg8::Gemm g{(const bf16_t*)(ws + WS_VV), (const bf16_t*)(ws + WS_WDN), NPTOK, DM, DFF}; pg8::StaticOrder S; S.init(NPTOK, DM, G, bid);
-        const float* x1 = (const float*)(ws + WS_QS); const EpiRes E{x1, x1 + (size_t)NPTOK * DM, mod, 5 * DM, p.out}; pg8::gemm_phase(lds, g, S, E);
+        const EpiRes<true> E{ws + WS_QS, nullptr, mod, 5 * DM, (bf16_t*)(ws + WS_OG)}; pg8::gemm_phase(lds, g, S, E);
         for (int it = bid; it < 256; it += G) small_gemm(lds, (const bf16_t*)(ws + WS_VV), (const bf16_t*)(ws + WS_WDN), DFF, it >> 4, it & 15, E); }
     else phase_ln<false>(p);
 }
```

Result: no change. 1.077 ms (-0.8%).
